# Optimization experiments

Measured on AMD Instinct MI355X. Metric: run time of the kernel, lower is better.

The kernel has to match this reference:

```python
"""Hybrid decoder trunk with Hymba-style parallel head groups: one inference step
for a prompt group and a sample group that share all weights.

Layer: h += W_o [NSA heads | GLA heads](RMSNorm(h)); h += SwiGLU(RMSNorm(h));
h += (p_l W_ple) * sigmoid(RMSNorm(h) W_pg).  Output: final RMSNorm.

Inputs
  x_prompt (BATCH, SEQ, D_MODEL), x_sample (DEC_BATCH, DEC_SEQ, D_MODEL)
  cache_nsa_kv (DEPTH, N_POOL_PAGES, PAGE_SIZE, 4, NSA_KV_HEADS, HEAD_DIM): paged rows
      [k_cmp, v_cmp, k_slc, v_slc] of the compressed and selected NSA branches
  cache_win_kv (DEPTH, DEC_BATCH, min(WINDOW, PAST_LEN), 2, NSA_KV_HEADS, HEAD_DIM):
      last rows [k_win, v_win] of the sliding-window branch
  state_gla (DEPTH, DEC_BATCH, GLA_HEADS, GLA_DK, GLA_DV)
  page_table (DEC_BATCH, PAST_LEN // PAGE_SIZE) int32
  p_prompt (DEPTH, BATCH, SEQ, D_PLE), p_sample (DEPTH, DEC_BATCH, DEC_SEQ, D_PLE)
Returns (y_prompt, y_sample, new_kv_prompt, new_kv_sample, new_win_prompt,
         new_win_sample, new_gla_prompt, new_gla_sample)
  y_prompt (BATCH, SEQ, D_MODEL), y_sample (DEC_BATCH, DEC_SEQ, D_MODEL)
  new_kv_prompt (DEPTH, BATCH, SEQ, 4, NSA_KV_HEADS, HEAD_DIM)
  new_kv_sample (DEPTH, DEC_BATCH, DEC_SEQ, 4, NSA_KV_HEADS, HEAD_DIM)
  new_win_prompt (DEPTH, BATCH, min(WINDOW, SEQ), 2, NSA_KV_HEADS, HEAD_DIM)
  new_win_sample (DEPTH, DEC_BATCH, min(WINDOW, PAST_LEN), 2, NSA_KV_HEADS, HEAD_DIM)
  new_gla_prompt (DEPTH, BATCH, GLA_HEADS, GLA_DK, GLA_DV)
  new_gla_sample (DEPTH, DEC_BATCH, GLA_HEADS, GLA_DK, GLA_DV)
"""
import math
import jax, jax.numpy as jnp
from jax import lax
import numpy as np

D_MODEL = 1024
BATCH = 4
SEQ = 4096
DEPTH = 1
DEC_BATCH = 32
DEC_SEQ = 4
PAST_LEN = 8192
PAGE_SIZE = 128

HEAD_DIM = 64
NSA_HEADS = 8
NSA_KV_HEADS = 2
NSA_GROUP = NSA_HEADS // NSA_KV_HEADS
CMP_LEN = 32
CMP_STRIDE = 16
CMP_RATIO = CMP_LEN // CMP_STRIDE
CMP_HIDDEN = 64
SLC_BLOCK = 64
SLC_RATIO = SLC_BLOCK // CMP_STRIDE
N_SELECT = 16
WINDOW = 512
Q_BLOCK = 128
N_KV_SLOTS = 6
GLA_HEADS = 4
GLA_DK = 64
GLA_DV = 128
GLA_LOWRANK = 16
GLA_NORMALIZER = 16.0
GLA_CHUNK = 32
N_BUCKETS = 32
MAX_DISTANCE = 128
D_FF = ((8 * D_MODEL + 767) // 768) * 256
D_PLE = 256
EPS = 1e-6
NEG_INF = -1e30
FORCED_SCORE = 1e9

NSA_Q_DIM = NSA_HEADS * HEAD_DIM
NSA_KV_DIM = N_KV_SLOTS * NSA_KV_HEADS * HEAD_DIM
NSA_GATE_DIM = 3 * NSA_HEADS
GLA_QK_DIM = GLA_HEADS * GLA_DK
GLA_V_DIM = GLA_HEADS * GLA_DV
MIX_WIDTH = NSA_Q_DIM + GLA_V_DIM
IN_SPLITS = (NSA_Q_DIM, NSA_KV_DIM, NSA_GATE_DIM, GLA_QK_DIM, GLA_QK_DIM, GLA_V_DIM, GLA_LOWRANK, GLA_V_DIM)
IN_DIM = sum(IN_SPLITS)


def rmsnorm(x, g):
    xf = x.astype(jnp.float32)
    xf = xf * lax.rsqrt(jnp.mean(xf * xf, axis=-1, keepdims=True) + EPS)
    return xf.astype(x.dtype) * g


def t5_bucket(dist):
    '''Causal T5 bucket of the distance t - s (int32).'''
    n = jnp.maximum(dist, 0)
    max_exact = N_BUCKETS // 2
    nf = jnp.maximum(n, 1).astype(jnp.float32)
    large = max_exact + (jnp.log(nf / max_exact) / math.log(MAX_DISTANCE / max_exact)
                         * (N_BUCKETS - max_exact)).astype(jnp.int32)
    large = jnp.minimum(large, N_BUCKETS - 1)
    return jnp.where(n < max_exact, n, large)


def split_projection(xn, w_in):
    '''Single combined input projection, columns partitioned among head groups.'''
    B, T, _ = xn.shape
    offs = np.cumsum(IN_SPLITS)[:-1].tolist()
    q_n, kv, gt, q_g, k_g, v_g, lr, g_g = jnp.split(xn @ w_in, offs, axis=-1)
    q_n = q_n.reshape(B, T, NSA_KV_HEADS, NSA_GROUP, HEAD_DIM)
    kv = kv.reshape(B, T, N_KV_SLOTS, NSA_KV_HEADS, HEAD_DIM)
    gt = jax.nn.sigmoid(gt).reshape(B, T, 3, NSA_KV_HEADS, NSA_GROUP, 1)
    q_g = q_g.reshape(B, T, GLA_HEADS, GLA_DK) * (GLA_DK ** -0.5)
    k_g = k_g.reshape(B, T, GLA_HEADS, GLA_DK)
    v_g = v_g.reshape(B, T, GLA_HEADS, GLA_DV)
    g_g = g_g.reshape(B, T, GLA_HEADS, GLA_DV)
    return q_n, kv, gt, q_g, k_g, v_g, lr, g_g


def compress_rows(rows, pe, w1, w2):
    '''NSA block compression phi: MLP over each length-CMP_LEN block (stride
    CMP_STRIDE) with intra-block position encoding. rows (B, T, G, HD) ->
    (B, n_cmp, G, HD), n_cmp = T // CMP_STRIDE - CMP_RATIO + 1.'''
    B, T, G, HD = rows.shape
    nb = T // CMP_STRIDE
    sub = rows[:, :nb * CMP_STRIDE].reshape(B, nb, CMP_STRIDE, G, HD)
    pe_r = pe.reshape(CMP_RATIO, CMP_STRIDE, HD)
    w1_r = w1.reshape(CMP_RATIO, CMP_STRIDE, HD, CMP_HIDDEN)
    n_cmp = nb - CMP_RATIO + 1
    h = sum(jnp.einsum('bnsgd,sdh->bngh', sub[:, j:j + n_cmp] + pe_r[j][:, None, :], w1_r[j])
            for j in range(CMP_RATIO))
    return jnp.einsum('bngh,hd->bngd', jax.nn.gelu(h), w2)


def nsa_query_block(q, pos, k_cmp, v_cmp, k_slc, v_slc, rel_bias):
    '''Compressed and selected NSA branches for one block of queries.
    q (B, Q, G, R, HD); pos (Q,) absolute positions; k_cmp/v_cmp (B, n_cmp, G, HD);
    k_slc/v_slc (B, G, n_slc, SLC_BLOCK, HD) raw rows grouped in selection blocks.'''
    B, Q, G, R, _ = q.shape
    scale = HEAD_DIM ** -0.5
    n_cmp = k_cmp.shape[1]
    n_slc = k_slc.shape[2]
    blk_end = jnp.arange(n_cmp, dtype=jnp.int32) * CMP_STRIDE + (CMP_LEN - 1)
    dist_c = pos[:, None] - blk_end[None, :]
    vis_c = (dist_c >= 0)[None, :, :, None, None]
    bias_c = rel_bias[t5_bucket(dist_c)].reshape(Q, n_cmp, G, R)
    s_c = jnp.einsum('bqgrd,bngd->bqngr', q, k_cmp).astype(jnp.float32) * scale + bias_c
    p_c = jax.nn.softmax(jnp.where(vis_c, s_c, NEG_INF), axis=2) * vis_c
    o_cmp = jnp.einsum('bqngr,bngd->bqgrd', p_c.astype(v_cmp.dtype), v_cmp)
    imp = jnp.swapaxes(p_c.sum(-1), 2, 3)
    lead = CMP_RATIO - 1
    total = SLC_RATIO * n_slc + lead
    imp = jnp.pad(imp, ((0, 0), (0, 0), (0, 0), (lead, total - lead - n_cmp)))
    span = SLC_RATIO * (n_slc - 1) + 1
    imp_slc = sum(imp[..., m - n + lead: m - n + lead + span: SLC_RATIO]
                  for m in range(SLC_RATIO) for n in range(CMP_RATIO))
    blk = jnp.arange(n_slc, dtype=jnp.int32)[None, :]
    cur = (pos // SLC_BLOCK)[:, None]
    vis_s = blk * SLC_BLOCK <= pos[:, None]
    forced = (blk == 0) | (blk == cur) | (blk == cur - 1)
    score = jnp.where(forced[None, :, None], FORCED_SCORE,
                      jnp.where(vis_s[None, :, None], imp_slc, -1.0))
    n_sel = min(N_SELECT, n_slc)
    _, idx = lax.top_k(score, n_sel)
    b_idx = jnp.arange(B)[:, None, None, None]
    g_idx = jnp.arange(G)[None, None, :, None]
    n_keys = n_sel * SLC_BLOCK
    ks = k_slc[b_idx, g_idx, idx].reshape(B, Q, G, n_keys, HEAD_DIM)
    vs = v_slc[b_idx, g_idx, idx].reshape(B, Q, G, n_keys, HEAD_DIM)
    key_pos = (idx[..., None] * SLC_BLOCK + jnp.arange(SLC_BLOCK, dtype=jnp.int32)).reshape(B, Q, G, n_keys)
    dist_s = pos[None, :, None, None] - key_pos
    table_g = rel_bias.reshape(N_BUCKETS, G, R).transpose(1, 0, 2)
    bias_s = table_g[g_idx, t5_bucket(dist_s)]
    s_s = jnp.einsum('bqgrd,bqgkd->bqgkr', q, ks).astype(jnp.float32) * scale + bias_s
    p_s = jax.nn.softmax(jnp.where((dist_s >= 0)[..., None], s_s, NEG_INF), axis=3)
    o_slc = jnp.einsum('bqgkr,bqgkd->bqgrd', p_s.astype(vs.dtype), vs)
    return o_cmp, o_slc


def nsa_global(q, pos, rows, cmp_pe, cmp_w1, cmp_w2, rel_bias, q_block):
    '''rows (B, T, 4, G, HD): raw [k_cmp, v_cmp, k_slc, v_slc] rows of positions 0..T-1.'''
    B, T = rows.shape[:2]
    k_cmp = compress_rows(rows[:, :, 0], cmp_pe[0], cmp_w1[0], cmp_w2[0])
    v_cmp = compress_rows(rows[:, :, 1], cmp_pe[1], cmp_w1[1], cmp_w2[1])
    n_slc = -(-T // SLC_BLOCK)
    slc = jnp.pad(rows[:, :, 2:4], ((0, 0), (0, n_slc * SLC_BLOCK - T), (0, 0), (0, 0), (0, 0)))
    slc = slc.reshape(B, n_slc, SLC_BLOCK, 2, NSA_KV_HEADS, HEAD_DIM).transpose(3, 0, 4, 1, 2, 5)
    Q = q.shape[1]
    nqb = Q // q_block
    qb = jnp.swapaxes(q.reshape(B, nqb, q_block, NSA_KV_HEADS, NSA_GROUP, HEAD_DIM), 0, 1)
    pb = pos.reshape(nqb, q_block)
    o_cmp, o_slc = lax.map(
        lambda a: nsa_query_block(a[0], a[1], k_cmp, v_cmp, slc[0], slc[1], rel_bias), (qb, pb))
    o_cmp = jnp.swapaxes(o_cmp, 0, 1).reshape(B, Q, NSA_KV_HEADS, NSA_GROUP, HEAD_DIM)
    o_slc = jnp.swapaxes(o_slc, 0, 1).reshape(B, Q, NSA_KV_HEADS, NSA_GROUP, HEAD_DIM)
    return o_cmp, o_slc


def window_attend(q, k, v, q_pos, k_pos, rel_bias):
    '''Sliding-window branch on banded blocks. q (B, N, Q, G, R, HD);
    k, v (B, N, K, G, HD); q_pos (N, Q); k_pos (N, K).'''
    B, N, Q, G, R, _ = q.shape
    K = k.shape[2]
    dist = q_pos[:, :, None] - k_pos[:, None, :]
    valid = ((dist >= 0) & (dist < WINDOW) & (k_pos[:, None, :] >= 0))[None, :, :, :, None, None]
    bias = rel_bias[t5_bucket(dist)].reshape(N, Q, K, G, R)
    s = jnp.einsum('bnqgrd,bnkgd->bnqkgr', q, k).astype(jnp.float32) * (HEAD_DIM ** -0.5) + bias
    p = jax.nn.softmax(jnp.where(valid, s, NEG_INF), axis=3)
    return jnp.einsum('bnqkgr,bnkgd->bnqgrd', p.astype(v.dtype), v)


def gla_chunked(q, k, v, log_a, s0):
    '''Per-token GLA recurrence S_t = diag(a_t) S_{t-1} + k_t^T v_t, o_t = q_t S_t,
    evaluated in chunks of GLA_CHUNK. q, k (B, T, H, DK); v (B, T, H, DV);
    log_a (B, T, H, DK) float32; s0 (B, H, DK, DV).'''
    B, T, H, _ = q.shape
    DV = v.shape[-1]
    C = min(GLA_CHUNK, T)
    nc = -(-T // C)
    pad = nc * C - T

    def blocks(a):
        a = jnp.pad(a.astype(jnp.float32), ((0, 0), (0, pad), (0, 0), (0, 0)))
        return jnp.swapaxes(a.reshape(B, nc, C, H, a.shape[-1]), 0, 1)

    causal = jnp.tril(jnp.ones((C, C), dtype=bool))

    def step(S, blk):
        qc, kc, vc, ac = blk
        b = jnp.cumsum(ac, axis=1)
        qe = qc * jnp.exp(b)
        ke = kc * jnp.exp(-b)
        att = jnp.where(causal, jnp.einsum('bihd,bjhd->bhij', qe, ke), 0.0)
        o = jnp.einsum('bhij,bjhv->bihv', att, vc) + jnp.einsum('bihd,bhdv->bihv', qe, S)
        b_last = b[:, -1]
        kd = kc * jnp.exp(b_last[:, None] - b)
        S = S * jnp.exp(b_last)[..., None] + jnp.einsum('bjhd,bjhv->bhdv', kd, vc)
        return S, o

    S, o = lax.scan(step, s0.astype(jnp.float32), (blocks(q), blocks(k), blocks(v), blocks(log_a)))
    o = jnp.swapaxes(o, 0, 1).reshape(B, nc * C, H, DV)[:, :T]
    return o, S


def gla_branch(q_g, k_g, v_g, lr, w_gk, b_gk, s0):
    B, T = q_g.shape[:2]
    log_a = jax.nn.log_sigmoid((lr @ w_gk + b_gk).astype(jnp.float32)) / GLA_NORMALIZER
    o, S = gla_chunked(q_g, k_g, v_g, log_a.reshape(B, T, GLA_HEADS, GLA_DK), s0)
    return o.astype(q_g.dtype), S


def mixer_output(o_cmp, o_slc, o_win, gates, o_gla, g_gla, gla_norm, w_o):
    B, T = o_cmp.shape[:2]
    o_nsa = (gates[:, :, 0] * o_cmp + gates[:, :, 1] * o_slc + gates[:, :, 2] * o_win).reshape(B, T, NSA_Q_DIM)
    o_g = (rmsnorm(o_gla, gla_norm) * jax.nn.silu(g_gla)).reshape(B, T, GLA_V_DIM)
    return jnp.concatenate([o_nsa, o_g], axis=-1) @ w_o


def mix_prompt(xn, w_in, cmp_pe, cmp_w1, cmp_w2, w_gk, b_gk, gla_norm, w_o, rel_bias):
    B, T, _ = xn.shape
    q_n, kv, gates, q_g, k_g, v_g, lr, g_g = split_projection(xn, w_in)
    pos = jnp.arange(T, dtype=jnp.int32)
    o_cmp, o_slc = nsa_global(q_n, pos, kv[:, :, :4], cmp_pe, cmp_w1, cmp_w2, rel_bias, min(Q_BLOCK, T))
    nb = T // Q_BLOCK
    nwb = WINDOW // Q_BLOCK
    wk = jnp.pad(kv[:, :, 4:], ((0, 0), (nwb * Q_BLOCK, 0), (0, 0), (0, 0), (0, 0)))
    wk = wk.reshape(B, nb + nwb, Q_BLOCK, 2, NSA_KV_HEADS, HEAD_DIM)
    band = jnp.concatenate([wk[:, j:j + nb] for j in range(nwb + 1)], axis=2)
    k_pos = (jnp.arange(nb, dtype=jnp.int32)[:, None] - nwb) * Q_BLOCK + jnp.arange((nwb + 1) * Q_BLOCK, dtype=jnp.int32)[None, :]
    o_win = window_attend(q_n.reshape(B, nb, Q_BLOCK, NSA_KV_HEADS, NSA_GROUP, HEAD_DIM),
                          band[:, :, :, 0], band[:, :, :, 1], pos.reshape(nb, Q_BLOCK), k_pos, rel_bias)
    o_win = o_win.reshape(B, T, NSA_KV_HEADS, NSA_GROUP, HEAD_DIM)
    s0 = jnp.zeros((B, GLA_HEADS, GLA_DK, GLA_DV), jnp.float32)
    o_gla, s_new = gla_branch(q_g, k_g, v_g, lr, w_gk, b_gk, s0)
    out = mixer_output(o_cmp, o_slc, o_win, gates, o_gla, g_g, gla_norm, w_o)
    keep = min(WINDOW, T)
    return out, kv[:, :, :4], kv[:, T - keep:, 4:], s_new


def mix_sample(xn, cache_kv, page_table, win_buf, s0, w_in, cmp_pe, cmp_w1, cmp_w2, w_gk, b_gk,
               gla_norm, w_o, rel_bias):
    B, Tn, _ = xn.shape
    q_n, kv, gates, q_g, k_g, v_g, lr, g_g = split_projection(xn, w_in)
    n_pages = page_table.shape[1]
    past_len = n_pages * cache_kv.shape[1]
    past = cache_kv[page_table].reshape(B, past_len, 4, NSA_KV_HEADS, HEAD_DIM)
    rows_full = jnp.concatenate([past, kv[:, :, :4].astype(past.dtype)], axis=1)
    pos = past_len + jnp.arange(Tn, dtype=jnp.int32)
    o_cmp, o_slc = nsa_global(q_n, pos, rows_full, cmp_pe, cmp_w1, cmp_w2, rel_bias, Tn)
    w_buf = win_buf.shape[1]
    win_full = jnp.concatenate([win_buf, kv[:, :, 4:].astype(win_buf.dtype)], axis=1)
    k_pos = past_len - w_buf + jnp.arange(w_buf + Tn, dtype=jnp.int32)
    o_win = window_attend(q_n[:, None], win_full[:, None, :, 0], win_full[:, None, :, 1],
                          pos[None], k_pos[None], rel_bias)[:, 0]
    o_gla, s_new = gla_branch(q_g, k_g, v_g, lr, w_gk, b_gk, s0)
    out = mixer_output(o_cmp, o_slc, o_win, gates, o_gla, g_g, gla_norm, w_o)
    return out, kv[:, :, :4], win_full[:, Tn:], s_new


def ffn_ple(h, p_l, norm_ffn, w_gate, w_up, w_down, w_ple, norm_ple, w_ple_gate):
    xn = rmsnorm(h, norm_ffn)
    h = h + (jax.nn.silu(xn @ w_gate) * (xn @ w_up)) @ w_down
    gate = jax.nn.sigmoid(rmsnorm(h, norm_ple) @ w_ple_gate)
    return h + (p_l @ w_ple) * gate


def setup_inputs(seed: int = 0) -> dict:
    key = jax.random.key(seed)
    ks = iter(jax.random.split(key, 32))
    nrm = lambda shape, s=1.0: jax.random.normal(next(ks), shape, jnp.float32) * s
    n_pages = PAST_LEN // PAGE_SIZE
    used = DEC_BATCH * n_pages
    n_pool = used + max(1, used // 4)
    w_buf = min(WINDOW, PAST_LEN)
    page_table = jax.random.permutation(next(ks), n_pool)[:used].reshape(DEC_BATCH, n_pages).astype(jnp.int32)
    return {
        'x_prompt': nrm((BATCH, SEQ, D_MODEL)),
        'x_sample': nrm((DEC_BATCH, DEC_SEQ, D_MODEL)),
        'cache_nsa_kv': nrm((DEPTH, n_pool, PAGE_SIZE, 4, NSA_KV_HEADS, HEAD_DIM)),
        'cache_win_kv': nrm((DEPTH, DEC_BATCH, w_buf, 2, NSA_KV_HEADS, HEAD_DIM)),
        'state_gla': nrm((DEPTH, DEC_BATCH, GLA_HEADS, GLA_DK, GLA_DV)),
        'page_table': page_table,
        'p_prompt': nrm((DEPTH, BATCH, SEQ, D_PLE)),
        'p_sample': nrm((DEPTH, DEC_BATCH, DEC_SEQ, D_PLE)),
        'norm_mix': 1.0 + nrm((DEPTH, D_MODEL), 0.1),
        'w_in': nrm((DEPTH, D_MODEL, IN_DIM), D_MODEL ** -0.5),
        'cmp_pe': nrm((DEPTH, 2, CMP_LEN, HEAD_DIM), 0.1),
        'cmp_w1': nrm((DEPTH, 2, CMP_LEN * HEAD_DIM, CMP_HIDDEN), (CMP_LEN * HEAD_DIM) ** -0.5),
        'cmp_w2': nrm((DEPTH, 2, CMP_HIDDEN, HEAD_DIM), CMP_HIDDEN ** -0.5),
        'w_gk': nrm((DEPTH, GLA_LOWRANK, GLA_QK_DIM), GLA_LOWRANK ** -0.5),
        'b_gk': nrm((DEPTH, GLA_QK_DIM), 0.1),
        'gla_norm': 1.0 + nrm((DEPTH, GLA_DV), 0.1),
        'w_o': nrm((DEPTH, MIX_WIDTH, D_MODEL), MIX_WIDTH ** -0.5),
        'norm_ffn': 1.0 + nrm((DEPTH, D_MODEL), 0.1),
        'w_gate': nrm((DEPTH, D_MODEL, D_FF), D_MODEL ** -0.5),
        'w_up': nrm((DEPTH, D_MODEL, D_FF), D_MODEL ** -0.5),
        'w_down': nrm((DEPTH, D_FF, D_MODEL), D_FF ** -0.5),
        'w_ple': nrm((DEPTH, D_PLE, D_MODEL), D_PLE ** -0.5),
        'norm_ple': 1.0 + nrm((DEPTH, D_MODEL), 0.1),
        'w_ple_gate': nrm((DEPTH, D_MODEL, D_MODEL), D_MODEL ** -0.5),
        'rel_bias': nrm((N_BUCKETS, NSA_HEADS), 0.5),
        'norm_final': 1.0 + nrm((D_MODEL,), 0.1),
    }


def reference(x_prompt, x_sample, cache_nsa_kv, cache_win_kv, state_gla, page_table, p_prompt, p_sample,
              norm_mix, w_in, cmp_pe, cmp_w1, cmp_w2, w_gk, b_gk, gla_norm, w_o, norm_ffn, w_gate, w_up,
              w_down, w_ple, norm_ple, w_ple_gate, rel_bias, norm_final):
    kv_p, kv_s, win_p, win_s, st_p, st_s = [], [], [], [], [], []
    h_p, h_s = x_prompt, x_sample
    for l in range(DEPTH):
        lw = (w_in[l], cmp_pe[l], cmp_w1[l], cmp_w2[l], w_gk[l], b_gk[l], gla_norm[l], w_o[l], rel_bias)
        fw = (norm_ffn[l], w_gate[l], w_up[l], w_down[l], w_ple[l], norm_ple[l], w_ple_gate[l])
        mix, rows, win, st = mix_prompt(rmsnorm(h_p, norm_mix[l]), *lw)
        h_p = ffn_ple(h_p + mix, p_prompt[l], *fw)
        kv_p.append(rows)
        win_p.append(win)
        st_p.append(st)
        mix, rows, win, st = mix_sample(rmsnorm(h_s, norm_mix[l]), cache_nsa_kv[l], page_table,
                                        cache_win_kv[l], state_gla[l], *lw)
        h_s = ffn_ple(h_s + mix, p_sample[l], *fw)
        kv_s.append(rows)
        win_s.append(win)
        st_s.append(st)
    y_prompt = rmsnorm(h_p, norm_final)
    y_sample = rmsnorm(h_s, norm_final)
    new_kv_prompt = jnp.stack(kv_p)
    new_kv_sample = jnp.stack(kv_s)
    new_win_prompt = jnp.stack(win_p)
    new_win_sample = jnp.stack(win_s)
    new_gla_prompt = jnp.stack(st_p)
    new_gla_sample = jnp.stack(st_s)
    return (y_prompt, y_sample, new_kv_prompt, new_kv_sample, new_win_prompt, new_win_sample, new_gla_prompt, new_gla_sample)
```

## Files before the change

kernel.hip:

```cpp
#include <hip/hip_runtime.h>
#include <cstdio>
#include <cstdint>

constexpr int DM = 1024, TP = 16384, TS = 128, MTOT = TP + TS, MPAD = 16640, SEQ = 4096, NBATCH = 4, DBATCH = 32, DSEQ = 4, PAST = 8192;
constexpr int NPROJ = 3072, DFF = 2816, DPLE = 256, NGU = 2 * DFF;
constexpr int C_QN = 0, C_KV = 512, C_WIN = 1024, C_GT = 1280, C_QG = 1304, C_KG = 1560, C_VG = 1816, C_LR = 2328, C_GG = 2344, NIN = 2856;
constexpr float EPS = 1e-6f;
constexpr size_t O_Y = 0, O_KV = (size_t)MTOT * 1024, O_WINP = O_KV + (size_t)MTOT * 512, O_WINS = O_WINP + 4 * 512 * 256,
                 O_GLAP = O_WINS + (size_t)32 * 512 * 256, O_GLAS = O_GLAP + 4 * 4 * 64 * 128, O_END = O_GLAS + (size_t)32 * 4 * 64 * 128;
namespace pg8 {
#define PG8_LAS __attribute__((address_space(3)))
typedef unsigned short bf16_t;
typedef short bf16x8 __attribute__((ext_vector_type(8)));
typedef float f32x4 __attribute__((ext_vector_type(4)));
typedef unsigned u32x4 __attribute__((ext_vector_type(4)));
constexpr int BM = 256, BK = 64, HALF = 128, HTB = HALF * BK * 2  , STAGE_BYTES = 8 * HTB, NXCD = 8, WGM = 8;

__host__ __device__ __forceinline__ int lds_byte(int r, int c) { const int st = (r >> 4) * 2 + (c >> 5), rr = r & 15, cc = c & 31, ob = rr * 64 + cc * 2; return st * 1024 + (ob ^ (((ob >> 9) & 1) << 5)); }
__host__ __device__ __forceinline__ void stage_rc(int b, int& R, int& C) { const int st = b / 1024, sb = b % 1024, swz = sb ^ (((sb >> 9) & 1) << 5); R = (st >> 1) * 16 + swz / 64; C = (st & 1) * 32 + (swz % 64) / 2; }
__host__ __device__ __forceinline__ int perm32(int rho) { const int n = rho >> 4, i = rho & 15; return 8 * (i >> 2) + 4 * n + (i & 3); }

struct Unit { int pm, pn; };
struct Gemm { const bf16_t* A; const bf16_t* Bt; int M, N, K; };

struct StaticOrder {
    int nM, nN, nwg, G, c;
    __host__ __device__ void init(int M, int N, int G_, int c_) { nM = M / BM; nN = N / BM; nwg = nM * nN; G = G_; c = c_; }
    __host__ __device__ bool next(int i, Unit& u) const {
        const long L = (long)i * G + c; if (L >= nwg) return false;
        int wgid = (int)L; { const int q = nwg / NXCD, r = nwg % NXCD, xcd = wgid % NXCD, off = wgid / NXCD; wgid = (xcd < r ? xcd * (q + 1) : r * (q + 1) + (xcd - r) * q) + off; }
        const int nig = WGM * nN, gid = wgid / nig, fm = gid * WGM, gsz = (nM - fm) < WGM ? (nM - fm) : WGM;
        u.pm = fm + ((wgid % nig) % gsz); u.pn = (wgid % nig) / gsz; return true;
    }
    __device__ __forceinline__ void a_ready(const Unit&) const {}
    __device__ __forceinline__ void done(const Unit&) const {}
};

__device__ __forceinline__ unsigned cvt_pk_bf16(float lo, float hi) { unsigned r; asm volatile("v_cvt_pk_bf16_f32 %0, %1, %2" : "=v"(r) : "v"(lo), "v"(hi)); return r; }

__device__ __forceinline__ u32x4 pack8(const f32x4 v0, const f32x4 v1) { u32x4 w; w.x = cvt_pk_bf16(v0[0], v0[1]); w.y = cvt_pk_bf16(v0[2], v0[3]); w.z = cvt_pk_bf16(v1[0], v1[1]); w.w = cvt_pk_bf16(v1[2], v1[3]); return w; }

struct EpiInProj {
    static constexpr bool PERM = true, AFTER_DRAIN = false;
    bf16_t* proj; float* out;
    __device__ __forceinline__ void operator()(const f32x4 (&acc)[2][2][4][2], const Unit& u, int wr, int wc, int fr, int fq) const {
        const int row0 = u.pm * BM + wr * 64 + fr, colb = u.pn * BM + wc * 32 + 8 * fq;
        const float sc = (u.pn < 2) ? 0.125f : 1.0f;
#pragma unroll
        for (int ai = 0; ai < 2; ++ai)
#pragma unroll
            for (int m = 0; m < 4; ++m) {
                const int r = row0 + ai * HALF + m * 16;
                if (r < MTOT) {
#pragma unroll
                    for (int bj = 0; bj < 2; ++bj) {
                        const int c = colb + bj * HALF;
                        const f32x4 v0 = acc[ai][bj][m][0] * sc, v1 = acc[ai][bj][m][1] * sc;
                        *(u32x4*)(proj + (size_t)r * NPROJ + c) = pack8(v0, v1);
                        if (u.pn == 2 || u.pn == 3) { float* o = out + O_KV + (size_t)r * 512 + (c - C_KV); *(f32x4*)o = v0; *(f32x4*)(o + 4) = v1; }
                        if (u.pn == 4) {
                            const int cc = c - C_WIN; float* o = nullptr;
                            if (r < TP) { const int pos = r & (SEQ - 1), b = r >> 12; if (pos >= SEQ - 512) o = out + O_WINP + ((size_t)(b * 512 + pos - (SEQ - 512)) * 256 + cc); }
                            else { const int rs = r - TP, b = rs >> 2, i = rs & 3; o = out + O_WINS + ((size_t)(b * 512 + 508 + i) * 256 + cc); }
                            if (o) { *(f32x4*)o = v0; *(f32x4*)(o + 4) = v1; }
                        }
                    }
                }
            }
    }
};
struct EpiResid {
    static constexpr bool PERM = true, AFTER_DRAIN = false;
    const float* baseA; const float* baseB;
    float* hout; bf16_t* hb; float* rowss;
    __device__ __forceinline__ void operator()(const f32x4 (&acc)[2][2][4][2], const Unit& u, int wr, int wc, int fr, int fq) const {
        const int row0 = u.pm * BM + wr * 64 + fr, colb = u.pn * BM + wc * 32 + 8 * fq;
#pragma unroll
        for (int ai = 0; ai < 2; ++ai)
#pragma unroll
            for (int m = 0; m < 4; ++m) {
                const int r = row0 + ai * HALF + m * 16;
                float ss = 0.f;
                if (r < MTOT) {
                    const float* bp = (r < TP) ? baseA + (size_t)r * 1024 : baseB + (size_t)(r - TP) * 1024;
#pragma unroll
                    for (int bj = 0; bj < 2; ++bj) {
                        const int c = colb + bj * HALF;
                        const f32x4 v0 = acc[ai][bj][m][0] + *(const f32x4*)(bp + c), v1 = acc[ai][bj][m][1] + *(const f32x4*)(bp + c + 4);
                        float* o = hout + (size_t)r * 1024 + c; *(f32x4*)o = v0; *(f32x4*)(o + 4) = v1;
                        *(u32x4*)(hb + (size_t)r * 1024 + c) = pack8(v0, v1);
                        ss += (v0[0] * v0[0] + v0[1] * v0[1]) + (v0[2] * v0[2] + v0[3] * v0[3]) + (v1[0] * v1[0] + v1[1] * v1[1]) + (v1[2] * v1[2] + v1[3] * v1[3]);
                    }
                }
                ss += __shfl_xor(ss, 16); ss += __shfl_xor(ss, 32);
                if (fq == 0 && r < MTOT) atomicAdd(rowss + r, ss);
            }
    }
};
struct EpiGateUp {
    static constexpr bool PERM = true, AFTER_DRAIN = false;
    bf16_t* act; const float* rowss;
    __device__ __forceinline__ void operator()(const f32x4 (&acc)[2][2][4][2], const Unit& u, int wr, int wc, int fr, int fq) const {
        const int row0 = u.pm * BM + wr * 64 + fr, colb = u.pn * HALF + wc * 32 + 8 * fq;
#pragma unroll
        for (int ai = 0; ai < 2; ++ai)
#pragma unroll
            for (int m = 0; m < 4; ++m) {
                const int r = row0 + ai * HALF + m * 16;
                if (r < MTOT) {
                    const float rstd = __builtin_amdgcn_rsqf(rowss[r] * (1.0f / 1024.0f) + EPS);
                    f32x4 o[2];
#pragma unroll
                    for (int n = 0; n < 2; ++n)
#pragma unroll
                        for (int e = 0; e < 4; ++e) { const float g = acc[ai][0][m][n][e] * rstd, up = acc[ai][1][m][n][e] * rstd; o[n][e] = g * up * __builtin_amdgcn_rcpf(1.0f + __expf(-g)); }
                    *(u32x4*)(act + (size_t)r * DFF + colb) = pack8(o[0], o[1]);
                }
            }
    }
};
struct EpiBf {
    static constexpr bool PERM = true, AFTER_DRAIN = false;
    bf16_t* O; int ldc;
    __device__ __forceinline__ void operator()(const f32x4 (&acc)[2][2][4][2], const Unit& u, int wr, int wc, int fr, int fq) const {
        const int row0 = u.pm * BM + wr * 64 + fr, colb = u.pn * BM + wc * 32 + 8 * fq;
#pragma unroll
        for (int ai = 0; ai < 2; ++ai)
#pragma unroll
            for (int m = 0; m < 4; ++m) {
                const int r = row0 + ai * HALF + m * 16;
                if (r < MTOT) {
#pragma unroll
                    for (int bj = 0; bj < 2; ++bj) *(u32x4*)(O + (size_t)r * ldc + colb + bj * HALF) = pack8(acc[ai][bj][m][0], acc[ai][bj][m][1]);
                }
            }
    }
};
struct EpiPleGate {
    static constexpr bool PERM = true, AFTER_DRAIN = false;
    const float* h2; const bf16_t* ple; const float* rowss2; float* y; float* rowss3;
    __device__ __forceinline__ void operator()(const f32x4 (&acc)[2][2][4][2], const Unit& u, int wr, int wc, int fr, int fq) const {
        const int row0 = u.pm * BM + wr * 64 + fr, colb = u.pn * BM + wc * 32 + 8 * fq;
#pragma unroll
        for (int ai = 0; ai < 2; ++ai)
#pragma unroll
            for (int m = 0; m < 4; ++m) {
                const int r = row0 + ai * HALF + m * 16;
                float ss = 0.f;
                if (r < MTOT) {
                    const float rstd = __builtin_amdgcn_rsqf(rowss2[r] * (1.0f / 1024.0f) + EPS);
#pragma unroll
                    for (int bj = 0; bj < 2; ++bj) {
                        const int c = colb + bj * HALF;
                        const u32x4 pw = *(const u32x4*)(ple + (size_t)r * 1024 + c);
                        const f32x4 b0 = *(const f32x4*)(h2 + (size_t)r * 1024 + c), b1 = *(const f32x4*)(h2 + (size_t)r * 1024 + c + 4);
                        float pv[8];
#pragma unroll
                        for (int e = 0; e < 4; ++e) { pv[2 * e] = __uint_as_float(pw[e] << 16); pv[2 * e + 1] = __uint_as_float(pw[e] & 0xffff0000u); }
                        f32x4 v0, v1;
#pragma unroll
                        for (int e = 0; e < 4; ++e) {
                            v0[e] = b0[e] + pv[e] * __builtin_amdgcn_rcpf(1.0f + __expf(-acc[ai][bj][m][0][e] * rstd));
                            v1[e] = b1[e] + pv[4 + e] * __builtin_amdgcn_rcpf(1.0f + __expf(-acc[ai][bj][m][1][e] * rstd));
                        }
                        float* o = y + (size_t)r * 1024 + c; *(f32x4*)o = v0; *(f32x4*)(o + 4) = v1;
                        ss += (v0[0] * v0[0] + v0[1] * v0[1]) + (v0[2] * v0[2] + v0[3] * v0[3]) + (v1[0] * v1[0] + v1[1] * v1[1]) + (v1[2] * v1[2] + v1[3] * v1[3]);
                    }
                }
                ss += __shfl_xor(ss, 16); ss += __shfl_xor(ss, 32);
                if (fq == 0 && r < MTOT) atomicAdd(rowss3 + r, ss);
            }
    }
};
template <class Epi, class Sched, bool ALIGN_EPI = false, bool SP2 = false>
__device__ __forceinline__ void gemm_phase(PG8_LAS unsigned char* lds, const Gemm g, const Sched& S, const Epi& E, const int tid) {
    const int wid = __builtin_amdgcn_readfirstlane(tid >> 6), lane = tid & 63, wr = wid >> 2, wc = wid & 3, fr = lane & 15, fq = lane >> 4;
    const int K = g.K, nt = K / BK;
    unsigned voffA[2], voffB[2];
#pragma unroll
    for (int i = 0; i < 2; ++i) { int R, C; stage_rc(tid * 16 + i * 8192, R, C); const int Rb = Epi::PERM ? ((R & ~31) + perm32(R & 31)) : R;
        voffA[i] = (unsigned)(R * K + C) * 2u; voffB[i] = (unsigned)(Rb * K + C) * 2u; }
    const size_t kstep = (size_t)(BK * 2);
    const size_t hstep = (size_t)HALF * K * 2;
    const size_t tstep = 2 * hstep;
    const unsigned ldsw = (unsigned)wid * 1024u;
    const int aoff = lds_byte(wr * 64 + fr, fq * 8), boff = lds_byte(wc * 32 + fr, fq * 8);
#define PG8_SA(b, h) (((b) * 2 + (h)) * HTB)
#define PG8_SB(b, h) ((4 + (b) * 2 + (h)) * HTB)
#define PG8_STAGE(bufoff, gbase, voff) do { _Pragma("unroll") for (int _i = 0; _i < 2; ++_i) \
        __builtin_amdgcn_global_load_lds((const unsigned*)((const char*)(gbase) + (voff)[_i]), (PG8_LAS unsigned*)(lds + (bufoff) + ldsw + _i * 8192), 16, 0, 0); } while (0)
#define PG8_LDA(dst, b, h) do { _Pragma("unroll") for (int m = 0; m < 4; ++m) _Pragma("unroll") for (int k = 0; k < 2; ++k) dst[m][k] = *(const PG8_LAS bf16x8*)(lds + PG8_SA(b, h) + aoff + m * 2048 + k * 1024); } while (0)
#define PG8_LDB(dst, b, h) do { _Pragma("unroll") for (int n = 0; n < 2; ++n) _Pragma("unroll") for (int k = 0; k < 2; ++k) dst[n][k] = *(const PG8_LAS bf16x8*)(lds + PG8_SB(b, h) + boff + n * 2048 + k * 1024); } while (0)
#define PG8_MMA(ai, bj, At, Bt) do { __builtin_amdgcn_s_setprio(1); _Pragma("unroll") for (int m = 0; m < 4; ++m) _Pragma("unroll") for (int n = 0; n < 2; ++n) _Pragma("unroll") for (int k = 0; k < 2; ++k) \
        acc[ai][bj][m][n] = __builtin_amdgcn_mfma_f32_16x16x32_bf16(Bt[n][k], At[m][k], acc[ai][bj][m][n], 0, 0, 0); __builtin_amdgcn_s_setprio(0); } while (0)
#define PG8_WAIT_V(n) asm volatile("s_waitcnt vmcnt(" #n ")" ::: "memory")
#define PG8_WAIT_L(n) asm volatile("s_waitcnt lgkmcnt(" #n ")" ::: "memory")
#define PG8_BAR __builtin_amdgcn_s_barrier()
#define PG8_SCHED __builtin_amdgcn_sched_barrier(0)
    Unit cur, nxt; int ui = 0;
    if (!S.next(0, cur)) return;
    f32x4 acc[2][2][4][2];
#pragma unroll
    for (int a = 0; a < 2; ++a)
#pragma unroll
        for (int b = 0; b < 2; ++b)
#pragma unroll
            for (int m = 0; m < 4; ++m)
#pragma unroll
                for (int n = 0; n < 2; ++n) acc[a][b][m][n] = (f32x4){0.f, 0.f, 0.f, 0.f};
    bf16x8 At[4][2], B0[2][2], B1[2][2];
    const char* cA = (const char*)g.A + (size_t)cur.pm * tstep; const char* cB = (const char*)g.Bt + (size_t)cur.pn * tstep;
    S.a_ready(cur);
    if constexpr (SP2) {
        PG8_STAGE(PG8_SB(0, 0), cB, voffB); PG8_STAGE(PG8_SB(0, 1), cB + hstep, voffB); PG8_STAGE(PG8_SA(0, 0), cA, voffA); PG8_STAGE(PG8_SA(0, 1), cA + hstep, voffA);
        if (wr == 1) PG8_BAR;
        PG8_WAIT_V(2); PG8_BAR;
        PG8_STAGE(PG8_SB(1, 0), cB + kstep, voffB); PG8_STAGE(PG8_SA(1, 0), cA + kstep, voffA); PG8_STAGE(PG8_SB(1, 1), cB + hstep + kstep, voffB);
        PG8_WAIT_V(6); PG8_BAR;
    } else {
        PG8_STAGE(PG8_SB(0, 0), cB, voffB); PG8_STAGE(PG8_SA(0, 0), cA, voffA); PG8_STAGE(PG8_SB(0, 1), cB + hstep, voffB); PG8_STAGE(PG8_SA(0, 1), cA + hstep, voffA);
        if (wr == 1) PG8_BAR;
        PG8_WAIT_V(4); PG8_BAR;
        PG8_STAGE(PG8_SB(1, 0), cB + kstep, voffB); PG8_STAGE(PG8_SA(1, 0), cA + kstep, voffA); PG8_STAGE(PG8_SB(1, 1), cB + hstep + kstep, voffB);
        PG8_WAIT_V(6); PG8_BAR;
    }
    for (;;) {
        const bool has_next = S.next(ui + 1, nxt);
        const char* nA = has_next ? (const char*)g.A + (size_t)nxt.pm * tstep : cA; const char* nB = has_next ? (const char*)g.Bt + (size_t)nxt.pn * tstep : cB;
        for (int t = 0; t < nt; t += 2) {
            const bool last = (t == nt - 2);
            const char* a1 = cA + (size_t)(t + 1) * kstep;
            const char* a2 = last ? nA : cA + (size_t)(t + 2) * kstep; const char* b2 = last ? nB : cB + (size_t)(t + 2) * kstep;
            const char* a3 = a2 + kstep; const char* b3 = b2 + kstep;
            if (last && has_next) S.a_ready(nxt);
            if constexpr (SP2) {
            PG8_LDB(B0, 0, 0); PG8_LDB(B1, 0, 1); PG8_SCHED; PG8_LDA(At, 0, 0); PG8_STAGE(PG8_SA(1, 1), a1 + hstep, voffA);
            PG8_WAIT_V(8); PG8_WAIT_L(0); PG8_BAR; PG8_MMA(0, 0, At, B0); PG8_MMA(0, 1, At, B1); PG8_BAR; PG8_SCHED;
            PG8_LDA(At, 0, 1); PG8_STAGE(PG8_SB(0, 0), b2, voffB); PG8_STAGE(PG8_SB(0, 1), b2 + hstep, voffB); PG8_STAGE(PG8_SA(0, 0), a2, voffA);
            PG8_WAIT_V(8); PG8_WAIT_L(0); PG8_BAR; PG8_MMA(1, 0, At, B0); PG8_MMA(1, 1, At, B1); PG8_BAR; PG8_SCHED;
            PG8_LDB(B0, 1, 0); PG8_LDB(B1, 1, 1); PG8_SCHED; PG8_LDA(At, 1, 0); PG8_STAGE(PG8_SA(0, 1), a2 + hstep, voffA);
            PG8_WAIT_V(8); PG8_WAIT_L(0); PG8_BAR; PG8_MMA(0, 0, At, B0); PG8_MMA(0, 1, At, B1); PG8_BAR; PG8_SCHED;
            PG8_LDA(At, 1, 1); PG8_STAGE(PG8_SB(1, 0), b3, voffB); PG8_STAGE(PG8_SB(1, 1), b3 + hstep, voffB); PG8_STAGE(PG8_SA(1, 0), a3, voffA);
            PG8_WAIT_V(8); PG8_WAIT_L(0); PG8_BAR; PG8_MMA(1, 0, At, B0); PG8_MMA(1, 1, At, B1); PG8_BAR; PG8_SCHED;
            } else {
            PG8_LDB(B0, 0, 0); PG8_SCHED; PG8_LDA(At, 0, 0); PG8_STAGE(PG8_SA(1, 1), a1 + hstep, voffA);
            PG8_WAIT_L(8); PG8_BAR; PG8_WAIT_L(0); PG8_MMA(0, 0, At, B0); PG8_BAR; PG8_SCHED;
            PG8_LDB(B1, 0, 1); PG8_STAGE(PG8_SB(0, 0), b2, voffB);
            PG8_BAR; PG8_WAIT_L(0); PG8_MMA(0, 1, At, B1); PG8_BAR;
            PG8_LDA(At, 0, 1); PG8_STAGE(PG8_SA(0, 0), a2, voffA);
            PG8_BAR; PG8_WAIT_L(0); PG8_MMA(1, 0, At, B0); PG8_BAR; PG8_SCHED;
            PG8_STAGE(PG8_SB(0, 1), b2 + hstep, voffB);
            PG8_WAIT_V(6); PG8_BAR; PG8_MMA(1, 1, At, B1); PG8_BAR;
            PG8_LDB(B0, 1, 0); PG8_SCHED; PG8_LDA(At, 1, 0); PG8_STAGE(PG8_SA(0, 1), a2 + hstep, voffA);
            PG8_WAIT_L(8); PG8_BAR; PG8_WAIT_L(0); PG8_MMA(0, 0, At, B0); PG8_BAR; PG8_SCHED;
            PG8_LDB(B1, 1, 1); PG8_STAGE(PG8_SB(1, 0), b3, voffB);
            PG8_BAR; PG8_WAIT_L(0); PG8_MMA(0, 1, At, B1); PG8_BAR;
            PG8_LDA(At, 1, 1); PG8_STAGE(PG8_SA(1, 0), a3, voffA);
            PG8_BAR; PG8_WAIT_L(0); PG8_MMA(1, 0, At, B0); PG8_BAR; PG8_SCHED;
            PG8_STAGE(PG8_SB(1, 1), b3 + hstep, voffB);
            PG8_WAIT_V(6); PG8_BAR; PG8_MMA(1, 1, At, B1); PG8_BAR;
            }
        }
        if constexpr (ALIGN_EPI) { if (wr == 0) PG8_BAR; }
        if constexpr (!Epi::AFTER_DRAIN) { E(acc, cur, wr, wc, fr, fq); S.done(cur); }
        if (!has_next) break;
#pragma unroll
        for (int a = 0; a < 2; ++a)
#pragma unroll
            for (int b = 0; b < 2; ++b)
#pragma unroll
                for (int m = 0; m < 4; ++m)
#pragma unroll
                    for (int n = 0; n < 2; ++n) acc[a][b][m][n] = (f32x4){0.f, 0.f, 0.f, 0.f};
        cur = nxt; cA = nA; cB = nB; ++ui;
        if constexpr (ALIGN_EPI) { if (wr == 1) PG8_BAR; }
    }
    PG8_WAIT_V(0);
    if constexpr (!ALIGN_EPI) { if (wr == 0) PG8_BAR; }
    PG8_BAR;
    if constexpr (Epi::AFTER_DRAIN) { E.fused(acc, cur, wr, wc, fr, fq, lds, wid, lane); S.done(cur); }
#undef PG8_SA
#undef PG8_SB
#undef PG8_STAGE
#undef PG8_LDA
#undef PG8_LDB
#undef PG8_MMA
#undef PG8_WAIT_V
#undef PG8_WAIT_L
#undef PG8_BAR
#undef PG8_SCHED
}
}


#define GAS __attribute__((address_space(1)))
#define LAS __attribute__((address_space(3)))
typedef unsigned short bf16;
typedef unsigned v4u __attribute__((ext_vector_type(4)));
typedef unsigned v2u __attribute__((ext_vector_type(2)));
typedef float f32x4 __attribute__((ext_vector_type(4)));
typedef float f32x2 __attribute__((ext_vector_type(2)));
typedef float f32x16 __attribute__((ext_vector_type(16)));
typedef short bf16x8 __attribute__((ext_vector_type(8)));
typedef short s16x4 __attribute__((ext_vector_type(4)));
typedef GAS unsigned gu32;
#define RLX_AGENT __ATOMIC_RELAXED, __HIP_MEMORY_SCOPE_AGENT
#define LDS_WAIT() asm volatile("s_waitcnt lgkmcnt(0)" ::: "memory")
#define VM_WAIT() asm volatile("s_waitcnt vmcnt(0)" ::: "memory")
__device__ __forceinline__ unsigned f2bf(float f) { unsigned u = __builtin_bit_cast(unsigned, f); return (u + 0x7fffu + ((u >> 16) & 1u)) >> 16; }
__device__ __forceinline__ unsigned pk2(float lo, float hi) { return f2bf(lo) | (f2bf(hi) << 16); }
__device__ __forceinline__ float bf2f(unsigned short h) { return __uint_as_float(((unsigned)h) << 16); }
__device__ __forceinline__ float bflo(unsigned w) { return __uint_as_float(w << 16); }
__device__ __forceinline__ float bfhi(unsigned w) { return __uint_as_float(w & 0xffff0000u); }

constexpr int NWAVES = 8;
constexpr size_t MiB = 1u << 20;
constexpr size_t WS_CTL = 0, CTL_ZERO_BYTES = 1 * MiB;
constexpr int CW_BAR = 4096;
constexpr size_t WS_ROWSS = 256 * 1024;
constexpr size_t WS_WIN = 2 * MiB;
constexpr size_t WS_WO = 8 * MiB;
constexpr size_t WS_WGU = 10 * MiB;
constexpr size_t WS_WDN = 21 * MiB;
constexpr size_t WS_WPG = 27 * MiB;
constexpr size_t WS_WPLE = 29 * MiB;
constexpr size_t WS_WC1 = 30 * MiB;
constexpr size_t WS_WC2 = 31 * MiB;
constexpr size_t WS_C1 = 31 * MiB + 65536;
constexpr size_t WS_KCP = 32 * MiB;
constexpr size_t WS_VCP = 33 * MiB;
constexpr size_t WS_KCS = 34 * MiB;
constexpr size_t WS_VCS = 38 * MiB;
constexpr size_t WS_DSC = 42 * MiB;
constexpr size_t WS_USC = 43 * MiB;
constexpr size_t WS_QB = 51 * MiB;
constexpr size_t WS_XN = 64 * MiB;
constexpr size_t WS_PPLE = 97 * MiB;
constexpr size_t WS_PROJ = 106 * MiB;
constexpr size_t WS_OWIN = 204 * MiB;
constexpr size_t WS_MIX = 221 * MiB;
constexpr size_t WS_OLOC = 254 * MiB;
constexpr size_t WS_H1 = 287 * MiB;
constexpr size_t WS_H1B = 353 * MiB;
constexpr size_t WS_ACT = 386 * MiB;
constexpr size_t WS_H2 = 476 * MiB;
constexpr size_t WS_H2B = 542 * MiB;
constexpr size_t WS_PLEB = 575 * MiB;
constexpr size_t WS_END = 608 * MiB;
constexpr int RING_BYTES = 131072;
constexpr int MISC_OFF = RING_BYTES + 320;
constexpr int LDS_BYTES = 163840;
#define XB_TMO      128
#define XB_XCNT(j)  (256  + 64 * (j))
#define XB_XSUB(j)  (1280 + 64 * (j))
#define XB_XGEN(j)  (2304 + 64 * (j))
#define XB_TOP      3328
#define XB_TOPGEN   3392
#define XCD_BAR_WORDS 3456
#define XB_SPIN_CAP (1u << 18)

__device__ __forceinline__ unsigned xb_ld(unsigned* p)              { return __hip_atomic_load(p, __ATOMIC_RELAXED, __HIP_MEMORY_SCOPE_AGENT); }
__device__ __forceinline__ unsigned xb_add(unsigned* p, unsigned v) { return __hip_atomic_fetch_add(p, v, __ATOMIC_RELAXED, __HIP_MEMORY_SCOPE_AGENT); }
__device__ __forceinline__ unsigned xb_xcc_id() { return (unsigned)__builtin_amdgcn_s_getreg((3 << 11) | 20) & 0xFu; }
#define XB_SPIN(cond, bar) do { unsigned _sp = 0; while (cond) { __builtin_amdgcn_s_sleep(1); \
    if ((++_sp & 255u) == 0u) { if (xb_ld(&(bar)[XB_TMO])) break; if (_sp > XB_SPIN_CAP) { atomicAdd(&(bar)[XB_TMO], 1u); break; } } } } while (0)

struct XcdBarrier {
    unsigned* bar; unsigned x;
    volatile LAS unsigned* st;
};

__device__ __forceinline__ XcdBarrier xcd_barrier_post(unsigned* bar, volatile LAS unsigned* st, const int tid) {
    XcdBarrier b; b.bar = bar; b.x = xb_xcc_id(); b.st = st;
    if (tid == 0) (void)xb_add(&bar[XB_XCNT(b.x)], 1u);
    return b;
}
__device__ __forceinline__ void xcd_barrier_complete(unsigned* bar, unsigned x, unsigned& nloc, unsigned& nx) {
    const unsigned G = gridDim.x * gridDim.y * gridDim.z;
    unsigned sum, cnt, mine, sp = 0u;
    for (;;) {
        sum = 0u; cnt = 0u; mine = 0u;
#pragma unroll
        for (unsigned j = 0; j < 16; ++j) { const unsigned c = xb_ld(&bar[XB_XCNT(j)]); sum += c; cnt += (c > 0u) ? 1u : 0u; mine = (j == x) ? c : mine; }
        if (sum == G) break;
        __builtin_amdgcn_s_sleep(1);
        if ((++sp & 255u) == 0u) { if (xb_ld(&bar[XB_TMO])) break; if (sp > XB_SPIN_CAP) { atomicAdd(&bar[XB_TMO], 1u); break; } }
    }
    nloc = mine > 0u ? mine : 1u; nx = cnt > 0u ? cnt : 1u;
}

__device__ __forceinline__ void xcd_barrier(const XcdBarrier& b, const int tid) {
    asm volatile("s_waitcnt vmcnt(0)" ::: "memory");
    __syncthreads();
    if (tid == 0) {
        unsigned* bar = b.bar;
        __builtin_amdgcn_s_waitcnt(0);
        unsigned nloc = b.st[0], nx = b.st[1];
        if (nloc == 0u) { xcd_barrier_complete(bar, b.x, nloc, nx); b.st[0] = nloc; b.st[1] = nx; }
        const unsigned old = xb_add(&bar[XB_XSUB(b.x)], 1u);
        const unsigned gen = old / nloc;
        if (old + 1u == (gen + 1u) * nloc) {
            __builtin_amdgcn_fence(__ATOMIC_RELEASE, "agent");
            asm volatile("s_waitcnt vmcnt(0)" ::: "memory");
            const unsigned og = xb_add(&bar[XB_TOP], 1u);
            const unsigned tg = og / nx;
            if (og + 1u == (tg + 1u) * nx) xb_add(&bar[XB_TOPGEN], 1u);
            else XB_SPIN(xb_ld(&bar[XB_TOPGEN]) == tg, bar);
            __builtin_amdgcn_fence(__ATOMIC_ACQUIRE, "agent");
            xb_add(&bar[XB_XGEN(b.x)], 1u);
            asm volatile("s_waitcnt vmcnt(0)" ::: "memory");
        } else {
            XB_SPIN(xb_ld(&bar[XB_XGEN(b.x)]) == gen, bar);
            __builtin_amdgcn_fence(__ATOMIC_ACQUIRE, "agent");
            asm volatile("s_waitcnt vmcnt(0)" ::: "memory");
        }
    }
    __syncthreads();
}

struct Args { const float* in[26]; float* out; unsigned char* ws; int ph_lo, ph_hi; };
struct Frame {
    LAS unsigned char* lds;
    int tid, lane, wave, vcu, G;
};
__device__ __forceinline__ int hw_lane() { int l; asm volatile("v_mbcnt_lo_u32_b32 %0, -1, 0\n\tv_mbcnt_hi_u32_b32 %0, -1, %0" : "=v"(l)); return l; }
__device__ __forceinline__ int opaque(int x) { asm volatile("" : "+v"(x)); return x; }
__device__ __forceinline__ float wave_sum(float v) {
#pragma unroll
    for (int o = 1; o < 64; o <<= 1) v += __shfl_xor(v, o);
    return v;
}
__device__ __forceinline__ void p0_tr_item(const float* W, int ldw, int K, int nsrc, int nblk, bf16* WT, int mode, const float* kscale, LAS float* scr, int item, int lane) {
    const int kb = item / nblk, nb = item % nblk, k0 = 64 * kb, n0 = 32 * nb;
    const int nn = n0 + (lane & 31);
#pragma unroll 8
    for (int i = 0; i < 32; ++i) { const int kk = 2 * i + (lane >> 5); float v = 0.f; if (nn < nsrc) { v = W[(size_t)(k0 + kk) * ldw + nn]; if (kscale) v *= kscale[k0 + kk]; } scr[kk * 33 + (lane & 31)] = v; }
    LDS_WAIT(); asm volatile("" ::: "memory");
    const int c = lane & 7;
#pragma unroll
    for (int j = 0; j < 4; ++j) { const int n = (lane >> 3) + 8 * j; const LAS float* s = scr + (8 * c) * 33 + n;
        v4u o; o.x = pk2(s[0 * 33], s[1 * 33]); o.y = pk2(s[2 * 33], s[3 * 33]); o.z = pk2(s[4 * 33], s[5 * 33]); o.w = pk2(s[6 * 33], s[7 * 33]);
        const int ng = n0 + n; const int drow = (mode == 0) ? ng : (256 * (ng >> 7) + (ng & 127) + (mode == 2 ? 128 : 0));
        *(GAS v4u*)(WT + (size_t)drow * K + k0 + 8 * c) = o; }
    LDS_WAIT(); asm volatile("" ::: "memory");
}
__device__ __forceinline__ void rms_row_to_bf16(const float* xrow, const float* g, bf16* orow, int lane) {
    const GAS f32x4* xr = (const GAS f32x4*)xrow + lane; const GAS f32x4* gr = (const GAS f32x4*)g + lane;
    f32x4 v[4]; float s = 0.f;
#pragma unroll
    for (int j = 0; j < 4; ++j) { v[j] = xr[64 * j]; s += (v[j].x * v[j].x + v[j].y * v[j].y) + (v[j].z * v[j].z + v[j].w * v[j].w); }
    const float rstd = 1.0f / sqrtf(wave_sum(s) * (1.f / DM) + EPS);
    GAS unsigned long long* o8 = (GAS unsigned long long*)orow + lane;
#pragma unroll
    for (int j = 0; j < 4; ++j) { const f32x4 gg = gr[64 * j];
        o8[64 * j] = (unsigned long long)pk2(v[j].x * rstd * gg.x, v[j].y * rstd * gg.y) | ((unsigned long long)pk2(v[j].z * rstd * gg.z, v[j].w * rstd * gg.w) << 32); }
}
__device__ __forceinline__ void p0_prologue(const Frame& F, const Args& A) {
    unsigned char* ws = A.ws;
    LAS float* scr = (LAS float*)(F.lds + F.wave * 16384);
    const int gw = F.vcu * NWAVES + F.wave, NGW = F.G * NWAVES, lane = F.lane;
    constexpr int I_IN = 16 * 96, I_O = 16 * 32, I_G = 16 * 88, I_D = 44 * 32, I_PG = 16 * 32, I_PL = 4 * 32, I_C1 = 128  , I_C2 = 2 * 1 * 2;
    constexpr int NITEMS = I_IN + I_O + 2 * I_G + I_D + I_PG + I_PL + I_C1 + I_C2;
    for (int it = gw; it < NITEMS; it += NGW) {
        int r = it;
        if (r < I_IN) { p0_tr_item(A.in[9], NIN, 1024, NIN, 96, (bf16*)(ws + WS_WIN), 0, nullptr, scr, r, lane); continue; } r -= I_IN;
        if (r < I_O) { p0_tr_item(A.in[16], 1024, 1024, 1024, 32, (bf16*)(ws + WS_WO), 0, nullptr, scr, r, lane); continue; } r -= I_O;
        if (r < I_G) { p0_tr_item(A.in[18], DFF, 1024, DFF, 88, (bf16*)(ws + WS_WGU), 1, A.in[17], scr, r, lane); continue; } r -= I_G;
        if (r < I_G) { p0_tr_item(A.in[19], DFF, 1024, DFF, 88, (bf16*)(ws + WS_WGU), 2, A.in[17], scr, r, lane); continue; } r -= I_G;
        if (r < I_D) { p0_tr_item(A.in[20], 1024, DFF, 1024, 32, (bf16*)(ws + WS_WDN), 0, nullptr, scr, r, lane); continue; } r -= I_D;
        if (r < I_PG) { p0_tr_item(A.in[23], 1024, 1024, 1024, 32, (bf16*)(ws + WS_WPG), 0, A.in[22], scr, r, lane); continue; } r -= I_PG;
        if (r < I_PL) { p0_tr_item(A.in[21], 1024, 256, 1024, 32, (bf16*)(ws + WS_WPLE), 0, nullptr, scr, r, lane); continue; } r -= I_PL;
        if (r < I_C1) {
#pragma unroll
            for (int q4 = 0; q4 < 4; ++q4) { const int ch = (r * 4 + q4) * 64 + lane; const int l = ch & 63, ks = (ch >> 6) & 63, ht = (ch >> 12) & 1, jj = (ch >> 13) & 1, slot = ch >> 14;
                const float* src = A.in[11] + ((size_t)slot * 2048 + jj * 1024 + 16 * ks + 8 * (l >> 5)) * 64 + 32 * ht + (l & 31);
                v4u o; o.x = pk2(src[0], src[64]); o.y = pk2(src[128], src[192]); o.z = pk2(src[256], src[320]); o.w = pk2(src[384], src[448]);
                *(GAS v4u*)((bf16*)(ws + WS_WC1) + (size_t)ch * 8) = o; }
            continue; } r -= I_C1;
        { const int slot = r / 2; p0_tr_item(A.in[12] + (size_t)slot * 64 * 64, 64, 64, 64, 2, (bf16*)(ws + WS_WC2) + (size_t)slot * 64 * 64, 0, nullptr, scr, r % 2, lane); }
    }
    if (F.vcu < 2) { const int slot = F.vcu; const float* pe = A.in[10] + slot * 2048 + F.wave * 256; const float* w1 = A.in[11] + (size_t)slot * 2048 * 64 + (size_t)F.wave * 256 * 64; float a = 0.f;
#pragma unroll 16
        for (int k = 0; k < 256; ++k) a += pe[k] * w1[k * 64 + lane];
        ((LAS float*)(F.lds + F.wave * 16384 + 12288))[lane] = a; __syncthreads();
        if (F.wave == 0) { float t = 0.f;
#pragma unroll
            for (int w = 0; w < 8; ++w) t += ((LAS float*)(F.lds + w * 16384 + 12288))[lane];
            ((float*)(ws + WS_C1))[slot * 64 + lane] = t; }
    }
    bf16* XN = (bf16*)(ws + WS_XN);
    for (int m = gw; m < MPAD; m += NGW) {
        if (m < MTOT) { const float* xr = (m < TP) ? A.in[0] + (size_t)m * DM : A.in[1] + (size_t)(m - TP) * DM; rms_row_to_bf16(xr, A.in[8], XN + (size_t)m * DM, lane); }
        else { GAS v4u* o = (GAS v4u*)(XN + (size_t)m * DM) + lane; o[0] = (v4u){0, 0, 0, 0}; o[64] = (v4u){0, 0, 0, 0}; }
    }
    bf16* PP = (bf16*)(ws + WS_PPLE);
    for (int m = gw; m < MPAD; m += NGW) {
        v2u o = (v2u){0, 0};
        if (m < MTOT) { const float* pr = (m < TP) ? A.in[6] + (size_t)m * DPLE : A.in[7] + (size_t)(m - TP) * DPLE; const f32x4 v = ((const GAS f32x4*)pr)[lane]; o.x = pk2(v.x, v.y); o.y = pk2(v.z, v.w); }
        ((GAS v2u*)(PP + (size_t)m * DPLE))[lane] = o;
        if (m >= MTOT) { GAS v4u* z = (GAS v4u*)((bf16*)(ws + WS_MIX) + (size_t)m * DM) + lane; z[0] = (v4u){0, 0, 0, 0}; z[64] = (v4u){0, 0, 0, 0}; }
    }
    for (int it = gw; it < DBATCH * 508; it += NGW) { const int b = it / 508, r = it % 508;
        ((GAS f32x4*)(A.out + O_WINS + (size_t)(b * 512 + r) * 256))[lane] = ((const GAS f32x4*)(A.in[3] + (size_t)(b * 512 + r + 4) * 256))[lane]; }
}

constexpr float LOG2E = 1.4426950408889634f;
typedef short v4i16_t __attribute__((ext_vector_type(4)));
__device__ __forceinline__ s16x4 vtr(LAS const unsigned char* p) { return __builtin_bit_cast(s16x4, __builtin_amdgcn_ds_read_tr16_b64_v4i16((LAS v4i16_t*)p)); }
__device__ __forceinline__ unsigned cvtpk(float lo, float hi) { typedef float f2 __attribute__((ext_vector_type(2))); typedef __bf16 b2 __attribute__((ext_vector_type(2))); f2 v = {lo, hi}; b2 b = __builtin_convertvector(v, b2); return __builtin_bit_cast(unsigned, b); }
__device__ __forceinline__ int t5_bucket(int n) {
    if (n < 16) return n;
    const int large = 16 + (int)(logf((float)n / 16.0f) / 2.0794415416798357f * 16.0f);
    return large < 31 ? large : 31;
}
constexpr int HI_BASE = 131072 + 512, AT_LUT = HI_BASE, HI_IMPA = AT_LUT + 4096, HI_IMPB = HI_IMPA + 2176, HI_SEL = HI_IMPB + 2176, HI_SCS = HI_SEL + 128, HI_TL = HI_SCS + 512, HI_XCH = HI_TL + 512, HI_END = HI_XCH + 8192;
constexpr int AT_K0 = 0, AT_V0 = 16384, AT_IMPA = 36864, AT_IMPB = AT_IMPA + 64 * 65 * 4 + 64, AT_SEL = AT_IMPB + 64 * 65 * 4 + 64, AT_MISC = AT_SEL + 1024, AT_QF = ((AT_MISC + 4096 + 1023) / 1024) * 1024, AT_END = AT_QF + 32768;
struct AttnLane {
    int koff;
    int kx;
    int voff0, voff1;
    int r32, h;
};
__device__ __forceinline__ AttnLane attn_lane(int lane) {
    AttnLane L; L.r32 = lane & 31; L.h = lane >> 5; L.koff = L.r32 * 128; L.kx = (L.r32 >> 1) & 7;
    const int i16 = lane & 15, q = i16 >> 2, p = i16 & 3, g1 = (lane >> 4) & 1;
    const int base = (4 * L.h + q) * 128 + g1 * 32 + (p >> 1) * 16 + (p & 1) * 8;
    L.voff0 = base + ((q >> 1) * 64); L.voff1 = base + (((q >> 1) ^ 1) * 64);
    return L;
}
__device__ __forceinline__ void attn_fill_lut(LAS float* lut, const float* rel_bias, int tid) {
    for (int e = tid; e < 1024; e += NWAVES * 64) { const int dist = e >> 3, hd = e & 7; lut[e] = rel_bias[t5_bucket(dist) * 8 + hd] * LOG2E; }
}
__device__ __forceinline__ void attn_commit(LAS unsigned char* kb, LAS unsigned char* vb, int tid, v4u k, v4u v) {
    const int row = tid >> 3, ch = tid & 7;
    *(LAS v4u*)(kb + row * 128 + ((ch ^ ((row >> 1) & 7)) << 4)) = k;
    *(LAS v4u*)(vb + row * 128 + ((ch ^ (((row >> 1) & 1) << 2)) << 4)) = v;
}
__device__ __forceinline__ f32x16 attn_qk(LAS const unsigned char* kb, int hf, const AttnLane& L, const bf16x8 (&qf)[4]) {
    f32x16 s = {};
#pragma unroll
    for (int ks = 0; ks < 4; ++ks) { const bf16x8 kf = *(LAS const bf16x8*)(kb + hf * 4096 + L.koff + (((2 * ks + L.h) ^ L.kx) << 4)); s = __builtin_amdgcn_mfma_f32_32x32x16_bf16(kf, qf[ks], s, 0, 0, 0); }
    return s;
}
__device__ __forceinline__ void attn_pv(LAS const unsigned char* vb, int hf, const AttnLane& L, const f32x16& p, f32x16 (&o)[2]) {
#pragma unroll
    for (int s = 0; s < 2; ++s) {
        v4u pw; pw.x = cvtpk(p[8 * s + 0], p[8 * s + 1]); pw.y = cvtpk(p[8 * s + 2], p[8 * s + 3]); pw.z = cvtpk(p[8 * s + 4], p[8 * s + 5]); pw.w = cvtpk(p[8 * s + 6], p[8 * s + 7]);
        const bf16x8 pb = __builtin_bit_cast(bf16x8, pw);
        const int rb = (32 * hf + 16 * s) * 128;
        { const s16x4 lo = vtr(vb + rb + L.voff0), hi = vtr(vb + rb + 1024 + L.voff0); const bf16x8 vf = {lo[0], lo[1], lo[2], lo[3], hi[0], hi[1], hi[2], hi[3]};
          o[0] = __builtin_amdgcn_mfma_f32_32x32x16_bf16(vf, pb, o[0], 0, 0, 0); }
        { const s16x4 lo = vtr(vb + rb + L.voff1), hi = vtr(vb + rb + 1024 + L.voff1); const bf16x8 vf = {lo[0], lo[1], lo[2], lo[3], hi[0], hi[1], hi[2], hi[3]};
          o[1] = __builtin_amdgcn_mfma_f32_32x32x16_bf16(vf, pb, o[1], 0, 0, 0); }
    }
}
__device__ __forceinline__ float max16(const f32x16& a) {
    float m0 = fmaxf(fmaxf(a[0], a[1]), fmaxf(a[2], a[3])), m1 = fmaxf(fmaxf(a[4], a[5]), fmaxf(a[6], a[7])), m2 = fmaxf(fmaxf(a[8], a[9]), fmaxf(a[10], a[11])), m3 = fmaxf(fmaxf(a[12], a[13]), fmaxf(a[14], a[15]));
    return fmaxf(fmaxf(m0, m1), fmaxf(m2, m3));
}
__device__ __forceinline__ float sum16(const f32x16& a) {
    return ((a[0] + a[1]) + (a[2] + a[3])) + ((a[4] + a[5]) + (a[6] + a[7])) + (((a[8] + a[9]) + (a[10] + a[11])) + ((a[12] + a[13]) + (a[14] + a[15])));
}
__device__ __forceinline__ float xmax32(float v) { const auto rr = __builtin_amdgcn_permlane32_swap(__float_as_uint(v), __float_as_uint(v), false, false); return fmaxf(__uint_as_float(rr[0]), __uint_as_float(rr[1])); }
__device__ __forceinline__ float xsum32(float v) { const auto rr = __builtin_amdgcn_permlane32_swap(__float_as_uint(v), __float_as_uint(v), false, false); return __uint_as_float(rr[0]) + __uint_as_float(rr[1]); }
__device__ __forceinline__ void attn_softmax_pv(LAS const unsigned char* vb, const AttnLane& L, f32x16& t0, f32x16& t1, float& m, float& lh, f32x16 (&o)[2]) {
    const float tm = xmax32(fmaxf(max16(t0), max16(t1)));
    if (__any(tm > m + 8.0f)) {
        const float mn = fmaxf(m, tm), mu0 = (mn == -INFINITY) ? 0.f : mn;
        const float alpha = __builtin_amdgcn_exp2f(m - mu0);
#pragma unroll
        for (int r = 0; r < 16; ++r) { o[0][r] *= alpha; o[1][r] *= alpha; }
        lh *= alpha; m = mn;
    }
    const float mu = (m == -INFINITY) ? 0.f : m;
#pragma unroll
    for (int r = 0; r < 16; ++r) { t0[r] = __builtin_amdgcn_exp2f(t0[r] - mu); t1[r] = __builtin_amdgcn_exp2f(t1[r] - mu); }
    lh += sum16(t0) + sum16(t1);
    attn_pv(vb, 0, L, t0, o); attn_pv(vb, 1, L, t1, o);
}
#define KEYIDX(hf, reg, h) (32 * (hf) + ((reg) & 3) + 8 * ((reg) >> 2) + 4 * (h))
__device__ __forceinline__ void score_far(f32x16& t0, f32x16& t1, float cb) {
#pragma unroll
    for (int r = 0; r < 16; ++r) { t0[r] = fmaf(t0[r], LOG2E, cb); t1[r] = fmaf(t1[r], LOG2E, cb); }
}
__device__ __forceinline__ void score_near1(f32x16& t, int hf, int h, LAS const float* lut, int hd, int dbase, int dstep, int dmax, int klim, bool colok) {
#pragma unroll
    for (int r = 0; r < 16; ++r) {
        const int ki = KEYIDX(hf, r, h); const int dist = dbase - dstep * ki; const int di = dist < 0 ? 0 : (dist > 127 ? 127 : dist); const float bv = lut[di * 8 + hd];
        const bool ok = colok && dist >= 0 && dist < dmax && ki < klim; const float v = fmaf(t[r], LOG2E, bv); t[r] = ok ? v : -INFINITY; }
}
__device__ __forceinline__ void score_near(f32x16& t0, f32x16& t1, int h, LAS const float* lut, int hd, int dbase, int dstep, int dmax, int klim, bool colok) {
    score_near1(t0, 0, h, lut, hd, dbase, dstep, dmax, klim, colok);
    __builtin_amdgcn_sched_barrier(0);
    score_near1(t1, 1, h, lut, hd, dbase, dstep, dmax, klim, colok);
    __builtin_amdgcn_sched_barrier(0);
}

__device__ __forceinline__ void win_unit(const Frame& F, const Args& A, LAS unsigned char* sh, int b, int g, int qb) {
    const bf16* PROJ = (const bf16*)(A.ws + WS_PROJ);
    const int lane = opaque(F.lane), w = F.wave, tid = w * 64 + lane;
    const AttnLane L = attn_lane(lane);
    const int tq = 64 * qb + 8 * w + (L.r32 >> 2), hd = g * 4 + (L.r32 & 3);
    const size_t tokq = (size_t)b * SEQ + tq;
    bf16x8 qf[4];
#pragma unroll
    for (int ks = 0; ks < 4; ++ks) qf[ks] = *(const bf16x8*)(PROJ + tokq * NPROJ + C_QN + hd * 64 + 16 * ks + 8 * L.h);
    LAS const float* lut = (LAS const float*)(sh + AT_LUT);
    const float bfar = lut[127 * 8 + hd];
    const int kt0 = qb >= 8 ? qb - 8 : 0, nt = qb - kt0 + 1;
    const int srow = tid >> 3, sch = tid & 7;
    const bf16* ksrc = PROJ + ((size_t)b * SEQ + srow) * NPROJ + C_WIN + g * 64 + sch * 8;
    v4u kr, vr;
    kr = *(const v4u*)(ksrc + (size_t)(64 * kt0) * NPROJ); vr = *(const v4u*)(ksrc + (size_t)(64 * kt0) * NPROJ + 128);
    __syncthreads();
    attn_commit(sh + AT_K0, sh + AT_V0, tid, kr, vr);
    __syncthreads();
    float m = -INFINITY, l = 0.f; f32x16 o[2]; o[0] = f32x16{}; o[1] = f32x16{};
    for (int it = 0; it < nt; ++it) {
        const int kt = kt0 + it, buf = it & 1;
        if (it + 1 < nt) { kr = *(const v4u*)(ksrc + (size_t)(64 * (kt + 1)) * NPROJ); vr = *(const v4u*)(ksrc + (size_t)(64 * (kt + 1)) * NPROJ + 128); }
        LAS const unsigned char* kb = sh + AT_K0 + buf * 8192; LAS const unsigned char* vb = sh + AT_V0 + buf * 8192;
        f32x16 t0 = attn_qk(kb, 0, L, qf), t1 = attn_qk(kb, 1, L, qf);
        if (kt <= qb - 3 && kt >= qb - 7) score_far(t0, t1, bfar);
        else score_near(t0, t1, L.h, lut, hd, tq - 64 * kt, 1, 512, 64, true);
        attn_softmax_pv(vb, L, t0, t1, m, l, o);
        if (it + 1 < nt) attn_commit(sh + AT_K0 + (buf ^ 1) * 8192, sh + AT_V0 + (buf ^ 1) * 8192, tid, kr, vr);
        __syncthreads();
    }
    const float rl = 1.0f / xsum32(l);
    bf16* dst = (bf16*)(A.ws + WS_OWIN) + tokq * 512 + hd * 64;
#pragma unroll
    for (int dt = 0; dt < 2; ++dt)
#pragma unroll
        for (int rq = 0; rq < 4; ++rq) { v2u wv; wv.x = cvtpk(o[dt][4 * rq] * rl, o[dt][4 * rq + 1] * rl); wv.y = cvtpk(o[dt][4 * rq + 2] * rl, o[dt][4 * rq + 3] * rl);
            *(v2u*)(dst + 32 * dt + 8 * rq + 4 * L.h) = wv; }
}

__device__ __forceinline__ void nsa_unit(const Frame& F, const Args& A, LAS unsigned char* sh, int b, int g, int qb) {
    const bf16* PROJ = (const bf16*)(A.ws + WS_PROJ);
    const int lane = opaque(F.lane), w = F.wave, tid = w * 64 + lane;
    const AttnLane L = attn_lane(lane);
    const int qloc = 8 * w + (L.r32 >> 2);
    const int tq = 64 * qb + qloc, hd = g * 4 + (L.r32 & 3);
    const size_t tokq = (size_t)b * SEQ + tq;
    LAS bf16x8* qlds = (LAS bf16x8*)(sh + AT_QF) + tid;
    __syncthreads();
#pragma unroll
    for (int ks = 0; ks < 4; ++ks) qlds[ks * 512] = *(const bf16x8*)(PROJ + tokq * NPROJ + C_QN + hd * 64 + 16 * ks + 8 * L.h);
#define NSA_LOADQ() bf16x8 qf[4]; _Pragma("unroll") for (int ks = 0; ks < 4; ++ks) qf[ks] = qlds[ks * 512]
    LAS const float* lut = (LAS const float*)(sh + AT_LUT);
    const float bfar = lut[127 * 8 + hd];
    LAS float* impA = (LAS float*)(sh + AT_IMPA); LAS float* impB = (LAS float*)(sh + AT_IMPB);
    LAS unsigned long long* selm = (LAS unsigned long long*)(sh + AT_SEL);
    const int srow = tid >> 3, sch = tid & 7;
    v4u kr, vr;
    const int nct = (4 * qb + 3 + 63) >> 6;
    const bf16* kcs = (const bf16*)(A.ws + WS_KCP) + ((size_t)(b * 256 + srow) * 2 + g) * 64 + sch * 8;
    const bf16* vcs = (const bf16*)(A.ws + WS_VCP) + ((size_t)(b * 256 + srow) * 2 + g) * 64 + sch * 8;
    __syncthreads();
    for (int e = tid; e < 64 * 65; e += NWAVES * 64) { impA[e] = 0.f; impB[e] = 0.f; }
    float mc = -INFINITY, lc = 0.f;
    f32x16 oc[2]; oc[0] = f32x16{}; oc[1] = f32x16{};
#pragma unroll 1
    for (int pass = 0; pass < 2; ++pass) {
        kr = *(const v4u*)(kcs); vr = *(const v4u*)(vcs);
        __syncthreads();
        attn_commit(sh + AT_K0, sh + AT_V0, tid, kr, vr);
        __syncthreads();
        const float mu = (mc == -INFINITY) ? 0.f : mc, il = lc > 0.f ? 1.0f / lc : 0.f;
#pragma unroll 1
        for (int ct = 0; ct < nct; ++ct) {
            const int buf = ct & 1;
            if (ct + 1 < nct) { kr = *(const v4u*)(kcs + (size_t)(64 * (ct + 1)) * 128); vr = *(const v4u*)(vcs + (size_t)(64 * (ct + 1)) * 128); }
            LAS const unsigned char* kb = sh + AT_K0 + buf * 8192; LAS const unsigned char* vb = sh + AT_V0 + buf * 8192;
            NSA_LOADQ();
            f32x16 t0 = attn_qk(kb, 0, L, qf), t1 = attn_qk(kb, 1, L, qf);
            score_near(t0, t1, L.h, lut, hd, tq - 31 - 1024 * ct, 16, 1 << 30, 255 - 64 * ct, true);
            if (pass == 0) {
                const float tm = xmax32(fmaxf(max16(t0), max16(t1)));
                const float mn = fmaxf(mc, tm), mu0 = (mn == -INFINITY) ? 0.f : mn;
                const float alpha = __builtin_amdgcn_exp2f(mc - mu0);
                float ps = 0.f;
#pragma unroll
                for (int r = 0; r < 16; ++r) ps += __builtin_amdgcn_exp2f(t0[r] - mu0) + __builtin_amdgcn_exp2f(t1[r] - mu0);
                ps = xsum32(ps);
                lc = lc * alpha + ps; mc = mn;
            } else {
#pragma unroll
                for (int r = 0; r < 16; ++r) { t0[r] = __builtin_amdgcn_exp2f(t0[r] - mu) * il; t1[r] = __builtin_amdgcn_exp2f(t1[r] - mu) * il; }
                attn_pv(vb, 0, L, t0, oc); attn_pv(vb, 1, L, t1, oc);
#pragma unroll
                for (int hf = 0; hf < 2; ++hf) {
                    float x[16];
#pragma unroll
                    for (int r = 0; r < 16; ++r) { float v = hf ? t1[r] : t0[r]; v += __shfl_xor(v, 1); v += __shfl_xor(v, 2); x[r] = v; }
                    if ((L.r32 & 3) == 0) {
#pragma unroll
                        for (int rq = 0; rq < 4; ++rq) { const int jq = 16 * ct + 8 * hf + 2 * rq + L.h;
                            impA[qloc * 65 + jq] = 2.0f * (x[4 * rq] + x[4 * rq + 1] + x[4 * rq + 2]) + x[4 * rq + 3];
                            impB[qloc * 65 + jq + 1] = x[4 * rq + 3]; }
                    }
                }
            }
            if (ct + 1 < nct) attn_commit(sh + AT_K0 + (buf ^ 1) * 8192, sh + AT_V0 + (buf ^ 1) * 8192, tid, kr, vr);
            __syncthreads();
        }
    }
#pragma unroll 1
    for (int qi = 0; qi < 8; ++qi) {
        const int q = 8 * w + qi;
        unsigned long long mk;
        if (qb < 16) mk = (2ull << qb) - 1ull;
        else {
            const bool forced = (lane == 0) || (lane == qb) || (lane == qb - 1);
            const float sc = forced ? 1e9f : (lane <= qb ? impA[q * 65 + lane] + impB[q * 65 + lane] : -1.0f);
            int rank = 0;
#pragma unroll 8
            for (int jj = 0; jj < 64; ++jj) { const float ov = __uint_as_float(__builtin_amdgcn_readlane(__float_as_uint(sc), jj)); rank += ((ov > sc) || (ov == sc && jj < lane)) ? 1 : 0; }
            mk = __ballot(rank < 16 && lane <= qb);
        }
        if (lane == 0) selm[q] = mk;
    }
    __syncthreads();
    const unsigned long long mysel = selm[qloc];
    unsigned long long um = 0ull;
#pragma unroll 8
    for (int q_ = 0; q_ < 64; ++q_) um |= selm[q_];
    um = ((unsigned long long)__builtin_amdgcn_readfirstlane((unsigned)(um >> 32)) << 32) | (unsigned long long)__builtin_amdgcn_readfirstlane((unsigned)um);
    const bf16* ksrc = PROJ + ((size_t)b * SEQ + srow) * NPROJ + C_KV + 2 * 128 + g * 64 + sch * 8;
    float m = -INFINITY, l = 0.f; f32x16 o[2]; o[0] = f32x16{}; o[1] = f32x16{};
    int j = __builtin_ctzll(um); um &= um - 1;
    kr = *(const v4u*)(ksrc + (size_t)(64 * j) * NPROJ); vr = *(const v4u*)(ksrc + (size_t)(64 * j) * NPROJ + 128);
    attn_commit(sh + AT_K0, sh + AT_V0, tid, kr, vr);
    __syncthreads();
    int buf = 0;
#pragma unroll 1
    for (;;) {
        const int jn = um ? __builtin_ctzll(um) : -1; um &= um - 1;
        if (jn >= 0) { kr = *(const v4u*)(ksrc + (size_t)(64 * jn) * NPROJ); vr = *(const v4u*)(ksrc + (size_t)(64 * jn) * NPROJ + 128); }
        LAS const unsigned char* kb = sh + AT_K0 + buf * 8192; LAS const unsigned char* vb = sh + AT_V0 + buf * 8192;
        const bool selj = (mysel >> j) & 1ull;
        if (__any(selj)) {
            NSA_LOADQ();
            f32x16 t0 = attn_qk(kb, 0, L, qf), t1 = attn_qk(kb, 1, L, qf);
            if (j <= qb - 3) score_far(t0, t1, selj ? bfar : -INFINITY);
            else score_near(t0, t1, L.h, lut, hd, tq - 64 * j, 1, 1 << 30, 64, selj);
            attn_softmax_pv(vb, L, t0, t1, m, l, o);
        }
        if (jn >= 0) attn_commit(sh + AT_K0 + (buf ^ 1) * 8192, sh + AT_V0 + (buf ^ 1) * 8192, tid, kr, vr);
        __syncthreads();
        if (jn < 0) break;
        j = jn; buf ^= 1;
    }
    const bf16* gp = PROJ + tokq * NPROJ + C_GT + hd;
    const float g0 = 1.0f / (1.0f + __expf(-bf2f(gp[0]))), g1 = 1.0f / (1.0f + __expf(-bf2f(gp[8]))), g2 = 1.0f / (1.0f + __expf(-bf2f(gp[16])));
    const float rl = g1 / xsum32(l);
    const bf16* ow = (const bf16*)(A.ws + WS_OWIN) + tokq * 512 + hd * 64;
    bf16* dst = (bf16*)(A.ws + WS_MIX) + tokq * 1024 + hd * 64;
#pragma unroll
    for (int dt = 0; dt < 2; ++dt)
#pragma unroll
        for (int rq = 0; rq < 4; ++rq) { const int d0 = 32 * dt + 8 * rq + 4 * L.h; const v2u wv = *(const v2u*)(ow + d0);
            const float a0 = g0 * oc[dt][4 * rq] + rl * o[dt][4 * rq] + g2 * bflo(wv.x), a1 = g0 * oc[dt][4 * rq + 1] + rl * o[dt][4 * rq + 1] + g2 * bfhi(wv.x);
            const float a2 = g0 * oc[dt][4 * rq + 2] + rl * o[dt][4 * rq + 2] + g2 * bflo(wv.y), a3 = g0 * oc[dt][4 * rq + 3] + rl * o[dt][4 * rq + 3] + g2 * bfhi(wv.y);
            v2u ov; ov.x = cvtpk(a0, a1); ov.y = cvtpk(a2, a3); *(v2u*)(dst + d0) = ov; }
}
#undef NSA_LOADQ

__device__ __forceinline__ v4u pack_f32x8(const float* p) { const f32x4 a = *(const f32x4*)p, b = *(const f32x4*)(p + 4); v4u w; w.x = pk2(a.x, a.y); w.y = pk2(a.z, a.w); w.z = pk2(b.x, b.y); w.w = pk2(b.z, b.w); return w; }
__device__ __forceinline__ void samp_load(const Args& A, int mode, int tile, int b, int g, int srow, int sch, v4u& kr, v4u& vr) {
    const bf16* PROJ = (const bf16*)(A.ws + WS_PROJ);
    kr = (v4u){0, 0, 0, 0}; vr = (v4u){0, 0, 0, 0};
    if (mode == 0) {
        const size_t off = ((size_t)(b * 512 + 64 * tile + srow) * 2 + g) * 64 + sch * 8;
        kr = *(const v4u*)((const bf16*)(A.ws + WS_KCS) + off); vr = *(const v4u*)((const bf16*)(A.ws + WS_VCS) + off);
    } else if (mode == 1) {
        if (tile < 128) { const int page = ((const int*)A.in[5])[b * 64 + (tile >> 1)]; const int row = (tile & 1) * 64 + srow;
            const float* p = A.in[2] + ((size_t)(page * 128 + row) * 4 + 2) * 128 + g * 64 + sch * 8; kr = pack_f32x8(p); vr = pack_f32x8(p + 128); }
        else if (srow < 4) { const bf16* p = PROJ + (size_t)(TP + b * 4 + srow) * NPROJ + C_KV + 2 * 128 + g * 64 + sch * 8; kr = *(const v4u*)p; vr = *(const v4u*)(p + 128); }
    } else {
        const int idx = 64 * tile + srow;
        if (idx < 512) { const float* p = A.in[3] + ((size_t)(b * 512 + idx) * 2) * 128 + g * 64 + sch * 8; kr = pack_f32x8(p); vr = pack_f32x8(p + 128); }
        else if (idx < 516) { const bf16* p = PROJ + (size_t)(TP + b * 4 + idx - 512) * NPROJ + C_WIN + g * 64 + sch * 8; kr = *(const v4u*)p; vr = *(const v4u*)(p + 128); }
    }
}
__device__ __forceinline__ void samp_stage_tile(const Args& A, int mode, int tile, int b, int g, int lane, LAS unsigned char* kb, LAS unsigned char* vb) {
#pragma unroll 1
    for (int i0 = 0; i0 < 8; i0 += 2) {
        v4u kr[2], vr[2];
#pragma unroll
        for (int i = 0; i < 2; ++i) samp_load(A, mode, tile, b, g, (lane >> 3) + 8 * (i0 + i), lane & 7, kr[i], vr[i]);
#pragma unroll
        for (int i = 0; i < 2; ++i) { const int row = (lane >> 3) + 8 * (i0 + i), ch = lane & 7;
            *(LAS v4u*)(kb + row * 128 + ((ch ^ ((row >> 1) & 7)) << 4)) = kr[i];
            *(LAS v4u*)(vb + row * 128 + ((ch ^ (((row >> 1) & 1) << 2)) << 4)) = vr[i]; }
    }
}
__device__ __forceinline__ void samp_unit(const Frame& F, const Args& A, LAS unsigned char* sh, int b, int g) {
    const bf16* PROJ = (const bf16*)(A.ws + WS_PROJ);
    const int lane = opaque(F.lane), w = F.wave, tid = w * 64 + lane;
    const AttnLane L = attn_lane(lane);
    const bool colok = L.r32 < 16;
    const int qi = (L.r32 >> 2) & 3, hd = g * 4 + (L.r32 & 3);
    const int pos = PAST + qi;
    const size_t tokq = (size_t)TP + b * 4 + qi;
    LAS unsigned char* kb = sh + w * 16384; LAS unsigned char* vb = kb + 8192;
    LAS float* lut = (LAS float*)(sh + AT_LUT);
    LAS float* impA = (LAS float*)(sh + HI_IMPA); LAS float* impB = (LAS float*)(sh + HI_IMPB);
    LAS unsigned long long* selm = (LAS unsigned long long*)(sh + HI_SEL);
    LAS float* scs = (LAS float*)(sh + HI_SCS);
    LAS int* tlist = (LAS int*)(sh + HI_TL);
    LAS float* xch = (LAS float*)(sh + HI_XCH);
    bf16x8 qf[4];
#pragma unroll
    for (int ks = 0; ks < 4; ++ks) qf[ks] = *(const bf16x8*)(PROJ + tokq * NPROJ + C_QN + hd * 64 + 16 * ks + 8 * L.h);
    const float bfar = lut[127 * 8 + hd];
    __syncthreads();
    for (int e = tid; e < 4 * 132; e += NWAVES * 64) { impA[e] = 0.f; impB[e] = 0.f; }
    f32x16 oc[2]; oc[0] = f32x16{}; oc[1] = f32x16{};
    {
        samp_stage_tile(A, 0, w, b, g, lane, kb, vb);
        f32x16 t0 = attn_qk(kb, 0, L, qf), t1 = attn_qk(kb, 1, L, qf);
        score_near(t0, t1, L.h, lut, hd, pos - 31 - 1024 * w, 16, 1 << 30, 511 - 64 * w, colok);
        const float tm = xmax32(fmaxf(max16(t0), max16(t1)));
        xch[(w * 64 + lane) * 4] = tm;
        __syncthreads();
        float M = -INFINITY;
#pragma unroll
        for (int ww = 0; ww < 8; ++ww) M = fmaxf(M, xch[(ww * 64 + lane) * 4]);
        const float mu = (M == -INFINITY) ? 0.f : M;
#pragma unroll
        for (int r = 0; r < 16; ++r) { t0[r] = __builtin_amdgcn_exp2f(t0[r] - mu); t1[r] = __builtin_amdgcn_exp2f(t1[r] - mu); }
        const float ps = xsum32(sum16(t0) + sum16(t1));
        xch[(w * 64 + lane) * 4 + 1] = ps;
        __syncthreads();
        float Lc = 0.f;
#pragma unroll
        for (int ww = 0; ww < 8; ++ww) Lc += xch[(ww * 64 + lane) * 4 + 1];
        const float il = Lc > 0.f ? 1.0f / Lc : 0.f;
#pragma unroll
        for (int r = 0; r < 16; ++r) { t0[r] *= il; t1[r] *= il; }
        attn_pv(vb, 0, L, t0, oc); attn_pv(vb, 1, L, t1, oc);
#pragma unroll
        for (int hf = 0; hf < 2; ++hf) {
            float x[16];
#pragma unroll
            for (int r = 0; r < 16; ++r) { float v = hf ? t1[r] : t0[r]; v += __shfl_xor(v, 1); v += __shfl_xor(v, 2); x[r] = v; }
            if ((L.r32 & 3) == 0 && colok) {
#pragma unroll
                for (int rq = 0; rq < 4; ++rq) { const int jq = 16 * w + 8 * hf + 2 * rq + L.h;
                    impA[qi * 132 + jq] = 2.0f * (x[4 * rq] + x[4 * rq + 1] + x[4 * rq + 2]) + x[4 * rq + 3];
                    impB[qi * 132 + jq + 1] = x[4 * rq + 3]; }
            }
        }
    }
    __syncthreads();
    if (w == 0) {
        unsigned long long ulo = 0ull, uhi = 0ull;
#pragma unroll 1
        for (int q = 0; q < 4; ++q) {
            const int j0 = lane, j1 = lane + 64;
            const float s0 = (j0 == 0) ? 1e9f : impA[q * 132 + j0] + impB[q * 132 + j0];
            const float s1 = (j1 == 127) ? 1e9f : impA[q * 132 + j1] + impB[q * 132 + j1];
            scs[j0] = s0; scs[j1] = s1;
            LDS_WAIT(); asm volatile("" ::: "memory");
            int r0 = 0, r1 = 0;
#pragma unroll 8
            for (int jj = 0; jj < 128; ++jj) { const float ov = scs[jj]; r0 += ((ov > s0) || (ov == s0 && jj < j0)) ? 1 : 0; r1 += ((ov > s1) || (ov == s1 && jj < j1)) ? 1 : 0; }
            const unsigned long long mlo = __ballot(r0 < 15), mhi = __ballot(r1 < 15);
            if (lane == 0) { selm[2 * q] = mlo; selm[2 * q + 1] = mhi; }
            ulo |= mlo; uhi |= mhi;
            LDS_WAIT(); asm volatile("" ::: "memory");
        }
        if (lane == 0) { int n = 0; for (int j = 0; j < 64; ++j) if ((ulo >> j) & 1ull) tlist[1 + n++] = j; for (int j = 0; j < 64; ++j) if ((uhi >> j) & 1ull) tlist[1 + n++] = 64 + j; tlist[1 + n++] = 128; tlist[0] = n; }
    }
    __syncthreads();
    const unsigned long long mylo = selm[2 * qi], myhi = selm[2 * qi + 1];
    const int nsel = tlist[0];
    const bf16* gp = PROJ + tokq * NPROJ + C_GT + hd;
    const float g0 = 1.0f / (1.0f + __expf(-bf2f(gp[0]))), g1 = 1.0f / (1.0f + __expf(-bf2f(gp[8]))), g2 = 1.0f / (1.0f + __expf(-bf2f(gp[16])));
#pragma unroll
    for (int r = 0; r < 16; ++r) { oc[0][r] *= g0; oc[1][r] *= g0; }
#pragma unroll 1
    for (int br = 0; br < 2; ++br) {
        const int nt = br == 0 ? nsel : 9;
        float m = -INFINITY, l = 0.f; f32x16 o[2]; o[0] = f32x16{}; o[1] = f32x16{};
#pragma unroll 1
        for (int it = w; it < nt; it += 8) {
            const int j = br == 0 ? tlist[1 + it] : it;
            samp_stage_tile(A, 1 + br, j, b, g, lane, kb, vb);
            f32x16 t0 = attn_qk(kb, 0, L, qf), t1 = attn_qk(kb, 1, L, qf);
            if (br == 0) {
                const bool selj = colok && (j >= 128 ? true : (j < 64 ? ((mylo >> j) & 1ull) : ((myhi >> (j - 64)) & 1ull)));
                if (j <= 125) score_far(t0, t1, selj ? bfar : -INFINITY);
                else score_near(t0, t1, L.h, lut, hd, pos - 64 * j, 1, 1 << 30, 64, selj);
            } else score_near(t0, t1, L.h, lut, hd, pos - (PAST - 512 + 64 * j), 1, 512, 516 - 64 * j, colok);
            attn_softmax_pv(vb, L, t0, t1, m, l, o);
        }
        l = xsum32(l);
        xch[(w * 64 + lane) * 4 + 2] = m; xch[(w * 64 + lane) * 4 + 3] = l;
        __syncthreads();
        float M = -INFINITY;
#pragma unroll
        for (int ww = 0; ww < 8; ++ww) M = fmaxf(M, xch[(ww * 64 + lane) * 4 + 2]);
        float Lt = 0.f;
#pragma unroll
        for (int ww = 0; ww < 8; ++ww) { const float mw = xch[(ww * 64 + lane) * 4 + 2]; Lt += (mw == -INFINITY) ? 0.f : xch[(ww * 64 + lane) * 4 + 3] * __builtin_amdgcn_exp2f(mw - M); }
        const float sc = (m == -INFINITY || !(Lt > 0.f)) ? 0.f : (br == 0 ? g1 : g2) * __builtin_amdgcn_exp2f(m - M) / Lt;
#pragma unroll
        for (int r = 0; r < 16; ++r) { oc[0][r] += sc * o[0][r]; oc[1][r] += sc * o[1][r]; }
        __syncthreads();
    }
    { LAS float* part = (LAS float*)kb;
#pragma unroll
      for (int r = 0; r < 16; ++r) { part[r * 64 + lane] = oc[0][r]; part[(16 + r) * 64 + lane] = oc[1][r]; } }
    __syncthreads();
    if (w == 0 && colok) {
        float res[32];
#pragma unroll
        for (int r = 0; r < 32; ++r) { float a = 0.f;
#pragma unroll
            for (int ww = 0; ww < 8; ++ww) a += ((LAS const float*)(sh + ww * 16384))[r * 64 + lane];
            res[r] = a; }
        bf16* dst = (bf16*)(A.ws + WS_MIX) + tokq * 1024 + hd * 64;
#pragma unroll
        for (int dt = 0; dt < 2; ++dt)
#pragma unroll
            for (int rq = 0; rq < 4; ++rq) { const int d0 = 32 * dt + 8 * rq + 4 * L.h;
                v2u ov; ov.x = cvtpk(res[16 * dt + 4 * rq], res[16 * dt + 4 * rq + 1]); ov.y = cvtpk(res[16 * dt + 4 * rq + 2], res[16 * dt + 4 * rq + 3]); *(v2u*)(dst + d0) = ov; }
    }
}

__device__ __forceinline__ float gelu_tanh(float x) { const float u = 0.7978845608028654f * (x + 0.044715f * x * x * x); const float t = 1.0f - 2.0f / (1.0f + __expf(2.0f * u)); return 0.5f * x * (1.0f + t); }
constexpr int CM_X = 0, CM_SB = 2064  , CM_H = 32 * CM_SB + 1024, CM_HCOL = 272  , CM_HT = 32 * CM_HCOL, CM_END = CM_H + 4 * CM_HT;
constexpr int NCU_P = 4 * 2 * 2 * 9, NCU_S = 32 * 2 * 2 * 17;
__device__ __forceinline__ int cmp_decode(int u) { if (u < NCU_S) return (1 << 20) | ((u / 68) << 12) | (((u / 34) & 1) << 9) | (((u / 17) & 1) << 8) | (u % 17); const int j = u - NCU_S; return ((j / 36) << 12) | (((j / 18) & 1) << 9) | (((j / 9) & 1) << 8) | (j % 9); }
#define CU_SAMPLE(c) ((c) >> 20)
#define CU_B(c) (((c) >> 12) & 255)
#define CU_SLOT(c) (((c) >> 9) & 1)
#define CU_G(c) (((c) >> 8) & 1)
#define CU_GRP(c) ((c) & 255)
__device__ __forceinline__ void cmp_issue(const Args& A, const int c, int tid, v4u (&R)[16]) {
    if (CU_SAMPLE(c)) {
        const float* cache = A.in[2]; const int* pt = (const int*)A.in[5] + CU_B(c) * 64;
#pragma unroll
        for (int i = 0; i < 16; ++i) { const int q = tid + 512 * i, row = q >> 4, pc = q & 15; int p = 16 * 31 * CU_GRP(c) + row; p = p < PAST ? p : PAST - 1;
            const int page = pt[p >> 7];
            R[i] = *(const v4u*)(cache + ((size_t)(page * 128 + (p & 127)) * 4 + CU_SLOT(c)) * 128 + CU_G(c) * 64 + pc * 4); }
    } else {
        const bf16* PROJ = (const bf16*)(A.ws + WS_PROJ);
#pragma unroll
        for (int i = 0; i < 8; ++i) { const int q = tid + 512 * i, row = q >> 3, pc = q & 7; int p = 16 * 31 * CU_GRP(c) + row; p = p < SEQ ? p : SEQ - 1;
            R[i] = *(const v4u*)(PROJ + ((size_t)CU_B(c) * SEQ + p) * NPROJ + C_KV + CU_SLOT(c) * 128 + CU_G(c) * 64 + pc * 8); }
#pragma unroll
        for (int i = 8; i < 16; ++i) R[i] = (v4u){0u, 0u, 0u, 0u};
    }
}
__device__ __forceinline__ void cmp_commit(LAS unsigned char* sh, const int c, int tid, const v4u (&R)[16]) {
    if (CU_SAMPLE(c)) {
#pragma unroll
        for (int i = 0; i < 16; ++i) { const int q = tid + 512 * i, row = q >> 4, pc = q & 15;
            v2u w; w.x = pk2(__uint_as_float(R[i].x), __uint_as_float(R[i].y)); w.y = pk2(__uint_as_float(R[i].z), __uint_as_float(R[i].w));
            *(LAS v2u*)(sh + CM_X + (row >> 4) * CM_SB + (row & 15) * 128 + pc * 8) = w; }
    } else {
#pragma unroll
        for (int i = 0; i < 8; ++i) { const int q = tid + 512 * i, row = q >> 3, pc = q & 7; *(LAS v4u*)(sh + CM_X + (row >> 4) * CM_SB + (row & 15) * 128 + pc * 16) = R[i]; }
    }
}
__device__ __forceinline__ void cmp_phase(const Frame& F, const Args& A, LAS unsigned char* sh) {
    const int lane = opaque(F.lane), w = F.wave, tid = w * 64 + lane, r32 = lane & 31, h = lane >> 5;
    const int j = w & 1, ht = (w >> 1) & 1, kh = w >> 2;
    v4u R[16];
    int u = F.vcu;
    if (u >= NCU_S + NCU_P) return;
    int cu = cmp_decode(u);
    cmp_issue(A, cu, tid, R);
    for (;;) {
        __syncthreads();
        cmp_commit(sh, cu, tid, R);
        __syncthreads();
        const int cur = cu;
        const int un = u + F.G; const bool more = un < NCU_S + NCU_P;
        cu = cmp_decode(more ? un : u); cmp_issue(A, cu, tid, R);
        { const bf16* wf = (const bf16*)(A.ws + WS_WC1) + ((size_t)(((CU_SLOT(cur) * 2 + j) * 2 + ht) * 64 + 32 * kh) * 64 + lane) * 8;
          LAS const unsigned char* xb = sh + CM_X + r32 * CM_SB + h * 16;
          f32x16 acc = {};
#pragma unroll 8
          for (int k2 = 0; k2 < 32; ++k2) { const int ks = 32 * kh + k2; const bf16x8 af = *(const bf16x8*)(wf + (size_t)k2 * 512);
              const bf16x8 bf = *(LAS const bf16x8*)(xb + (ks >> 2) * 128 + (ks & 3) * 32);
              acc = __builtin_amdgcn_mfma_f32_32x32x16_bf16(af, bf, acc, 0, 0, 0); }
          LAS unsigned char* hb = sh + CM_H + (j * 2 + kh) * CM_HT + r32 * CM_HCOL + (32 * ht + 4 * h) * 4;
#pragma unroll
          for (int rq = 0; rq < 4; ++rq) *(LAS f32x4*)(hb + 32 * rq) = (f32x4){acc[4 * rq], acc[4 * rq + 1], acc[4 * rq + 2], acc[4 * rq + 3]}; }
        __syncthreads();
        if (w < 2) {
            const float* c1p = (const float*)(A.ws + WS_C1) + CU_SLOT(cur) * 64;
            const bf16* W2 = (const bf16*)(A.ws + WS_WC2) + (size_t)CU_SLOT(cur) * 64 * 64;
            const int i1 = r32 < 31 ? r32 + 1 : 31;
            f32x16 oo = {};
#pragma unroll
            for (int ks = 0; ks < 4; ++ks) {
                const int hid0 = 16 * ks + 8 * h; float xv[8];
#pragma unroll
                for (int e4 = 0; e4 < 2; ++e4) {
                    const f32x4 a0 = *(LAS const f32x4*)(sh + CM_H + 0 * CM_HT + r32 * CM_HCOL + (hid0 + 4 * e4) * 4), a1 = *(LAS const f32x4*)(sh + CM_H + 1 * CM_HT + r32 * CM_HCOL + (hid0 + 4 * e4) * 4);
                    const f32x4 b0 = *(LAS const f32x4*)(sh + CM_H + 2 * CM_HT + i1 * CM_HCOL + (hid0 + 4 * e4) * 4), b1 = *(LAS const f32x4*)(sh + CM_H + 3 * CM_HT + i1 * CM_HCOL + (hid0 + 4 * e4) * 4);
                    const f32x4 cc = *(const f32x4*)(c1p + hid0 + 4 * e4);
#pragma unroll
                    for (int e = 0; e < 4; ++e) xv[4 * e4 + e] = gelu_tanh((a0[e] + a1[e]) + (b0[e] + b1[e]) + cc[e]);
                }
                v4u pw; pw.x = cvtpk(xv[0], xv[1]); pw.y = cvtpk(xv[2], xv[3]); pw.z = cvtpk(xv[4], xv[5]); pw.w = cvtpk(xv[6], xv[7]);
                const bf16x8 af = *(const bf16x8*)(W2 + (size_t)(32 * w + r32) * 64 + hid0);
                oo = __builtin_amdgcn_mfma_f32_32x32x16_bf16(af, __builtin_bit_cast(bf16x8, pw), oo, 0, 0, 0);
            }
            const int nsb = CU_SAMPLE(cur) ? 512 : 256, sb = 31 * CU_GRP(cur) + r32;
            if (r32 < 31 && sb < nsb - 1) {
                bf16* dst = (bf16*)(A.ws + (CU_SAMPLE(cur) ? (CU_SLOT(cur) ? WS_VCS : WS_KCS) : (CU_SLOT(cur) ? WS_VCP : WS_KCP))) + ((size_t)(CU_B(cur) * nsb + sb) * 2 + CU_G(cur)) * 64 + 32 * w + 4 * h;
#pragma unroll
                for (int rq = 0; rq < 4; ++rq) { v2u wv; wv.x = cvtpk(oo[4 * rq], oo[4 * rq + 1]); wv.y = cvtpk(oo[4 * rq + 2], oo[4 * rq + 3]); *(v2u*)(dst + 8 * rq) = wv; }
            }
        }
        if (!more) break;
        u = un;
    }
}

__device__ __forceinline__ float log_sigmoid(float x) { return fminf(x, 0.f) - __logf(1.0f + __expf(-fabsf(x))); }
constexpr int G_QE = 0, G_KE = 8192, G_KDT = 16384, G_V = 24576, G_ST = 40960, G_LR = 73728, G_SEG = 77824, G_DEC = 79872, G_END = 80128;
__device__ __forceinline__ int sw128(int row, int ch) { return row * 128 + ((ch ^ ((row >> 1) & 7)) << 4); }

__device__ __forceinline__ void gla_local(const Frame& F, const Args& A, LAS unsigned char* sh, int unit) {
    const int b = unit >> 6, hh = (unit >> 4) & 3, sc = unit & 15;
    const int lane = opaque(F.lane), w = F.wave, tid = w * 64 + lane, r32 = lane & 31, h = lane >> 5;
    const bf16* PROJ = (const bf16*)(A.ws + WS_PROJ);
    const size_t tok0 = (size_t)b * SEQ + 256 * sc;
    const int c = lane;
    float wg[16];
#pragma unroll
    for (int r = 0; r < 16; ++r) wg[r] = A.in[13][r * 256 + hh * 64 + c];
    const float bg = A.in[14][hh * 64 + c];
    float Bprev = 0.f;
    const int dvt = w >> 1, it = w & 1;
    f32x16 accS = {};
    const int i16 = lane & 15, tq = i16 >> 2, tp = i16 & 3, g1 = (lane >> 4) & 1;
    const int vcol = ((4 * (dvt ^ tq) + 2 * g1 + (tp >> 1)) << 4) + (tp & 1) * 8;
    __syncthreads();
#pragma unroll 1
    for (int n = 0; n < 4; ++n) {
        const size_t tb = tok0 + 64 * n;
        { const int trow = tid >> 3, pr = tid & 7; const unsigned lw = *(const unsigned*)(PROJ + (tb + trow) * NPROJ + C_LR + 2 * pr);
          LAS float* lr = (LAS float*)(sh + G_LR); lr[trow * 16 + 2 * pr] = bflo(lw); lr[trow * 16 + 2 * pr + 1] = bfhi(lw);
#pragma unroll
          for (int k2 = 0; k2 < 2; ++k2) { const int ch = pr * 2 + k2; const v4u vv = *(const v4u*)(PROJ + (tb + trow) * NPROJ + C_VG + hh * 128 + ch * 8);
              *(LAS v4u*)(sh + G_V + trow * 256 + ((ch ^ ((trow & 3) << 2)) << 4)) = vv; } }
        __syncthreads();
        float cum[8], qv[8], kv[8];
        { LAS const float* lr = (LAS const float*)(sh + G_LR); float run = 0.f;
#pragma unroll
          for (int k = 0; k < 8; ++k) { const int i = 8 * w + k; float x = bg;
#pragma unroll
              for (int r = 0; r < 16; ++r) x += lr[i * 16 + r] * wg[r];
              run += log_sigmoid(x) * (1.0f / 16.0f); cum[k] = run;
              qv[k] = 0.125f * bf2f(PROJ[(tb + i) * NPROJ + C_QG + hh * 64 + c]); kv[k] = bf2f(PROJ[(tb + i) * NPROJ + C_KG + hh * 64 + c]); }
          ((LAS float*)(sh + G_SEG))[w * 64 + c] = run; }
        __syncthreads();
        { LAS const float* seg = (LAS const float*)(sh + G_SEG); float pre = 0.f, tot = 0.f;
#pragma unroll
          for (int g_ = 0; g_ < 8; ++g_) { const float sv = seg[g_ * 64 + c]; tot += sv; if (g_ < w) pre += sv; }
          const float eB = __expf(Bprev);
          unsigned kdw[4];
#pragma unroll
          for (int k = 0; k < 8; ++k) { const int i = 8 * w + k; const float bb = pre + cum[k];
              const float qe = qv[k] * __expf(bb), ke = kv[k] * __expf(-bb), kd = kv[k] * __expf(tot - bb);
              *(LAS unsigned short*)(sh + G_QE + sw128(i, c >> 3) + (c & 7) * 2) = (unsigned short)f2bf(qe);
              *(LAS unsigned short*)(sh + G_KE + sw128(i, c >> 3) + (c & 7) * 2) = (unsigned short)f2bf(ke);
              ((bf16*)(A.ws + WS_QB))[(tb + i) * 256 + hh * 64 + c] = (bf16)f2bf(qe * eB);
              if (k & 1) kdw[k >> 1] |= f2bf(kd) << 16; else kdw[k >> 1] = f2bf(kd); }
          *(LAS v4u*)(sh + G_KDT + sw128(c, w)) = (v4u){kdw[0], kdw[1], kdw[2], kdw[3]};
          if (w == 0) ((LAS float*)(sh + G_DEC))[c] = __expf(tot);
          Bprev += tot; }
        __syncthreads();
        LAS const unsigned char* qeb = sh + G_QE; LAS const unsigned char* keb = sh + G_KE; LAS const unsigned char* vbase = sh + G_V;
        bf16x8 qfr[4];
#pragma unroll
        for (int ks = 0; ks < 4; ++ks) qfr[ks] = *(LAS const bf16x8*)(qeb + sw128(32 * it + r32, 2 * ks + h));
        f32x16 oT = {};
#pragma unroll
        for (int jt = 0; jt < 2; ++jt) {
            if (jt <= it) {
                f32x16 s = {};
#pragma unroll
                for (int ks = 0; ks < 4; ++ks) { const bf16x8 kf = *(LAS const bf16x8*)(keb + sw128(32 * jt + r32, 2 * ks + h)); s = __builtin_amdgcn_mfma_f32_32x32x16_bf16(kf, qfr[ks], s, 0, 0, 0); }
                if (jt == it) {
#pragma unroll
                    for (int r = 0; r < 16; ++r) { const int j = (r & 3) + 8 * (r >> 2) + 4 * h; if (j > r32) s[r] = 0.f; }
                }
#pragma unroll
                for (int s2 = 0; s2 < 2; ++s2) {
                    v4u pw; pw.x = cvtpk(s[8 * s2], s[8 * s2 + 1]); pw.y = cvtpk(s[8 * s2 + 2], s[8 * s2 + 3]); pw.z = cvtpk(s[8 * s2 + 4], s[8 * s2 + 5]); pw.w = cvtpk(s[8 * s2 + 6], s[8 * s2 + 7]);
                    const int row = 32 * jt + 16 * s2 + 4 * h + tq;
                    const s16x4 lo = vtr(vbase + row * 256 + vcol), hi = vtr(vbase + (row + 8) * 256 + vcol);
                    const bf16x8 vf = {lo[0], lo[1], lo[2], lo[3], hi[0], hi[1], hi[2], hi[3]};
                    oT = __builtin_amdgcn_mfma_f32_32x32x16_bf16(vf, __builtin_bit_cast(bf16x8, pw), oT, 0, 0, 0);
                }
            }
        }
        if (n > 0) {
            LAS const unsigned char* stb = sh + G_ST + (n & 1) * 16384;
#pragma unroll
            for (int ks = 0; ks < 4; ++ks) { const bf16x8 sf = *(LAS const bf16x8*)(stb + sw128(32 * dvt + r32, 2 * ks + h)); oT = __builtin_amdgcn_mfma_f32_32x32x16_bf16(sf, qfr[ks], oT, 0, 0, 0); }
        }
        { float* op = (float*)(A.ws + WS_OLOC) + (tb + 32 * it + r32) * 512 + hh * 128 + 32 * dvt + 4 * h;
#pragma unroll
          for (int rq = 0; rq < 4; ++rq) *(f32x4*)(op + 8 * rq) = (f32x4){oT[4 * rq], oT[4 * rq + 1], oT[4 * rq + 2], oT[4 * rq + 3]}; }
        { const float dec = ((LAS const float*)(sh + G_DEC))[32 * it + r32];
#pragma unroll
          for (int r = 0; r < 16; ++r) accS[r] *= dec;
#pragma unroll
          for (int ks = 0; ks < 4; ++ks) {
              const bf16x8 kdf = *(LAS const bf16x8*)(sh + G_KDT + sw128(32 * it + r32, 2 * ks + h));
              const int row = 16 * ks + 8 * h + tq;
              const s16x4 lo = vtr(vbase + row * 256 + vcol), hi = vtr(vbase + (row + 4) * 256 + vcol);
              const bf16x8 vf = {lo[0], lo[1], lo[2], lo[3], hi[0], hi[1], hi[2], hi[3]};
              accS = __builtin_amdgcn_mfma_f32_32x32x16_bf16(vf, kdf, accS, 0, 0, 0);
          }
          LAS unsigned char* stn = sh + G_ST + ((n + 1) & 1) * 16384; const int d = 32 * it + r32;
#pragma unroll
          for (int r = 0; r < 16; ++r) { const int dv = 32 * dvt + (r & 3) + 8 * (r >> 2) + 4 * h; *(LAS unsigned short*)(stn + sw128(dv, d >> 3) + (d & 7) * 2) = (unsigned short)f2bf(accS[r]); } }
        __syncthreads();
    }
    { float* up = (float*)(A.ws + WS_USC) + (size_t)unit * 8192; const int d = 32 * it + r32;
#pragma unroll
      for (int r = 0; r < 16; ++r) { const int dv = 32 * dvt + (r & 3) + 8 * (r >> 2) + 4 * h; up[dv * 64 + d] = accS[r]; }
      if (w == 0) ((float*)(A.ws + WS_DSC))[unit * 64 + c] = __expf(Bprev); }
}

__device__ __forceinline__ void gla_out(const Frame& F, const Args& A, LAS unsigned char* sh, int unit) {
    const int b = unit >> 6, hh = (unit >> 4) & 3, sc = unit & 15;
    const int lane = opaque(F.lane), w = F.wave, tid = w * 64 + lane, r32 = lane & 31, h = lane >> 5;
    const bf16* PROJ = (const bf16*)(A.ws + WS_PROJ);
    const size_t tok0 = (size_t)b * SEQ + 256 * sc;
    const int d4 = (tid & 15) * 4, dvr = tid >> 4;
    f32x4 S[4];
#pragma unroll
    for (int k = 0; k < 4; ++k) S[k] = (f32x4){0.f, 0.f, 0.f, 0.f};
    const float* U0 = (const float*)(A.ws + WS_USC) + (size_t)(unit - sc) * 8192; const float* D0 = (const float*)(A.ws + WS_DSC) + (size_t)(unit - sc) * 64;
#pragma unroll 1
    for (int s = 0; s < sc; ++s) { const f32x4 dd = *(const f32x4*)(D0 + s * 64 + d4);
#pragma unroll
        for (int k = 0; k < 4; ++k) { const f32x4 u = *(const f32x4*)(U0 + (size_t)s * 8192 + (32 * k + dvr) * 64 + d4); S[k] = S[k] * dd + u; } }
    __syncthreads();
#pragma unroll
    for (int k = 0; k < 4; ++k) { const int dv = 32 * k + dvr; v2u wv; wv.x = pk2(S[k].x, S[k].y); wv.y = pk2(S[k].z, S[k].w);
        *(LAS v2u*)(sh + sw128(dv, d4 >> 3) + (d4 & 7) * 2) = wv; }
    if (sc == 15) {
        const f32x4 dd = *(const f32x4*)(D0 + 15 * 64 + d4); float* op = A.out + O_GLAP + (size_t)(b * 4 + hh) * 8192;
#pragma unroll
        for (int k = 0; k < 4; ++k) { const int dv = 32 * k + dvr; const f32x4 u = *(const f32x4*)(U0 + (size_t)15 * 8192 + dv * 64 + d4); const f32x4 e = S[k] * dd + u;
            op[(d4 + 0) * 128 + dv] = e.x; op[(d4 + 1) * 128 + dv] = e.y; op[(d4 + 2) * 128 + dv] = e.z; op[(d4 + 3) * 128 + dv] = e.w; }
    }
    __syncthreads();
    const size_t tok = tok0 + 32 * w + r32;
    f32x16 acc[4];
#pragma unroll
    for (int t = 0; t < 4; ++t) acc[t] = f32x16{};
#pragma unroll
    for (int ks = 0; ks < 4; ++ks) { const bf16x8 qb = *(const bf16x8*)((const bf16*)(A.ws + WS_QB) + tok * 256 + hh * 64 + 16 * ks + 8 * h);
#pragma unroll
        for (int t = 0; t < 4; ++t) { const bf16x8 sf = *(LAS const bf16x8*)(sh + sw128(32 * t + r32, 2 * ks + h)); acc[t] = __builtin_amdgcn_mfma_f32_32x32x16_bf16(sf, qb, acc[t], 0, 0, 0); } }
    const float* ol = (const float*)(A.ws + WS_OLOC) + tok * 512 + hh * 128;
    float ss = 0.f;
#pragma unroll
    for (int t = 0; t < 4; ++t)
#pragma unroll
        for (int rq = 0; rq < 4; ++rq) { const f32x4 v = *(const f32x4*)(ol + 32 * t + 8 * rq + 4 * h);
#pragma unroll
            for (int e = 0; e < 4; ++e) { acc[t][4 * rq + e] += v[e]; ss += acc[t][4 * rq + e] * acc[t][4 * rq + e]; } }
    ss += __shfl_xor(ss, 32);
    const float rstd = 1.0f / sqrtf(ss * (1.0f / 128.0f) + EPS);
    const float* gn = A.in[15]; const bf16* gg = PROJ + tok * NPROJ + C_GG + hh * 128;
    bf16* dst = (bf16*)(A.ws + WS_MIX) + tok * 1024 + 512 + hh * 128;
#pragma unroll
    for (int t = 0; t < 4; ++t)
#pragma unroll
        for (int rq = 0; rq < 4; ++rq) { const int dv0 = 32 * t + 8 * rq + 4 * h; const f32x4 gnv = *(const f32x4*)(gn + dv0); const v2u gw = *(const v2u*)(gg + dv0);
            const float gv[4] = {bflo(gw.x), bfhi(gw.x), bflo(gw.y), bfhi(gw.y)}; float y[4];
#pragma unroll
            for (int e = 0; e < 4; ++e) y[e] = acc[t][4 * rq + e] * rstd * gnv[e] * gv[e] / (1.0f + __expf(-gv[e]));
            v2u ov; ov.x = cvtpk(y[0], y[1]); ov.y = cvtpk(y[2], y[3]); *(v2u*)(dst + dv0) = ov; }
}

__device__ __forceinline__ void gla_sample(const Frame& F, const Args& A, LAS unsigned char* sh, int unit) {
    const int b = unit >> 2, hh = unit & 3, tid = F.wave * 64 + opaque(F.lane);
    const bf16* PROJ = (const bf16*)(A.ws + WS_PROJ);
    LAS float* la = (LAS float*)sh;
    LAS float* qs = la + 256;
    LAS float* ks = qs + 256;
    LAS float* op = ks + 256;
    LAS float* of = op + 2048;
    __syncthreads();
    if (tid < 256) { const int t = tid >> 6, c = tid & 63; const size_t tok = (size_t)TP + b * 4 + t; float x = A.in[14][hh * 64 + c];
#pragma unroll
        for (int r = 0; r < 16; ++r) x += bf2f(PROJ[tok * NPROJ + C_LR + r]) * A.in[13][r * 256 + hh * 64 + c];
        la[tid] = __expf(log_sigmoid(x) * (1.0f / 16.0f)); qs[tid] = 0.125f * bf2f(PROJ[tok * NPROJ + C_QG + hh * 64 + c]); ks[tid] = bf2f(PROJ[tok * NPROJ + C_KG + hh * 64 + c]); }
    __syncthreads();
    const int dv = tid & 127, cg = tid >> 7;
    const float* s0 = A.in[4] + (size_t)(b * 4 + hh) * 8192;
    float S[16];
#pragma unroll
    for (int k = 0; k < 16; ++k) S[k] = s0[(16 * cg + k) * 128 + dv];
#pragma unroll
    for (int t = 0; t < 4; ++t) { const float vv = bf2f(PROJ[((size_t)TP + b * 4 + t) * NPROJ + C_VG + hh * 128 + dv]); float o = 0.f;
#pragma unroll
        for (int k = 0; k < 16; ++k) { const int c = 16 * cg + k; S[k] = la[t * 64 + c] * S[k] + ks[t * 64 + c] * vv; o += qs[t * 64 + c] * S[k]; }
        op[(cg * 4 + t) * 128 + dv] = o; }
    float* so = A.out + O_GLAS + (size_t)(b * 4 + hh) * 8192;
#pragma unroll
    for (int k = 0; k < 16; ++k) so[(16 * cg + k) * 128 + dv] = S[k];
    __syncthreads();
    { const int t = tid >> 7; of[t * 128 + dv] = (op[(0 * 4 + t) * 128 + dv] + op[(1 * 4 + t) * 128 + dv]) + (op[(2 * 4 + t) * 128 + dv] + op[(3 * 4 + t) * 128 + dv]); }
    __syncthreads();
    { const int t = tid >> 7; float ss = 0.f;
      for (int k = 0; k < 128; ++k) { const float v = of[t * 128 + k]; ss += v * v; }
      const float rstd = 1.0f / sqrtf(ss * (1.0f / 128.0f) + EPS); const size_t tok = (size_t)TP + b * 4 + t;
      const float gv = bf2f(PROJ[tok * NPROJ + C_GG + hh * 128 + dv]);
      const float y = of[t * 128 + dv] * rstd * A.in[15][dv] * gv / (1.0f + __expf(-gv));
      ((bf16*)(A.ws + WS_MIX))[tok * 1024 + 512 + hh * 128 + dv] = (bf16)f2bf(y); }
}

#ifdef PROBE_PHASE
#define PREP(k) ((PROBE_PHASE) == (k) ? 2 : 1)
#else
#define PREP(k) 1
#endif
__device__ __forceinline__ void phase2(const Frame& F, const Args& A) {
    LAS unsigned char* sh = F.lds;
#ifndef SKIP_CMP
    _Pragma("unroll 1") for (int rep = 0; rep < PREP(21); ++rep) cmp_phase(F, A, sh);
#endif
    #ifndef SKIP_GLAL
    _Pragma("unroll 1") for (int rep = 0; rep < PREP(22); ++rep) for (int u = F.vcu; u < 256; u += F.G) gla_local(F, A, sh, u);
#endif
    #ifndef SKIP_GLAS
    _Pragma("unroll 1") for (int rep = 0; rep < PREP(24); ++rep) for (int u = F.vcu; u < 128; u += F.G) gla_sample(F, A, sh, u);
#endif
    __syncthreads();
    attn_fill_lut((LAS float*)(sh + AT_LUT), A.in[24], F.tid);
    __syncthreads();
    _Pragma("unroll 1") for (int rep = 0; rep < PREP(23); ++rep) for (int p = F.vcu; p < 256; p += F.G) { const int bg = p >> 5, s = p & 31;
#ifndef SKIP_WIN
 win_unit(F, A, sh, bg >> 1, bg & 1, 63 - s); win_unit(F, A, sh, bg >> 1, bg & 1, s);
#endif
 }
}
__device__ __forceinline__ void phase3(const Frame& F, const Args& A) {
    LAS unsigned char* sh = F.lds;
    #ifndef SKIP_GLAO
    _Pragma("unroll 1") for (int rep = 0; rep < PREP(31); ++rep) for (int u = F.vcu; u < 256; u += F.G) gla_out(F, A, sh, u);
#endif
    __syncthreads();
    attn_fill_lut((LAS float*)(sh + AT_LUT), A.in[24], F.tid);
    __syncthreads();
    #ifndef SKIP_SAMP
    _Pragma("unroll 1") for (int rep = 0; rep < PREP(32); ++rep) for (int u = F.vcu; u < 64; u += F.G) samp_unit(F, A, sh, u >> 1, u & 1);
#endif
    _Pragma("unroll 1") for (int rep = 0; rep < PREP(33); ++rep) for (int p = F.vcu; p < 256; p += F.G) { const int bg = p >> 5, s = p & 31;
#ifndef SKIP_NSA
 nsa_unit(F, A, sh, bg >> 1, bg & 1, 63 - s); nsa_unit(F, A, sh, bg >> 1, bg & 1, s);
#endif
 }
}

template <class Epi>
__device__ __forceinline__ void skinny_phase(const Frame& F, const bf16* Act, int lda, const bf16* Bt, int K, int ncolgrp, const Epi& E) {
    const int lane = hw_lane(), w = F.wave, c16 = lane & 15, kg = lane >> 4;
    const int tg = w & 1, kq = w >> 1, kq_len = K / 4;
    LAS f32x4* xs = (LAS f32x4*)F.lds;
    for (int job = blockIdx.x; job < 4 * ncolgrp; job += F.G) {
        const int cg = job >> 2, tok = TP + 32 * (job & 3) + 16 * tg + c16;
        const bf16* ap = Bt + (size_t)(16 * cg + c16) * K + kq * kq_len + 8 * kg;
        const bf16* bp = Act + (size_t)tok * lda + kq * kq_len + 8 * kg;
        f32x4 acc = {0.f, 0.f, 0.f, 0.f};
#pragma unroll 8
        for (int ks = 0; ks < kq_len / 32; ++ks) { const bf16x8 af = *(const bf16x8*)(ap + 32 * ks), bf = *(const bf16x8*)(bp + 32 * ks); acc = __builtin_amdgcn_mfma_f32_16x16x32_bf16(af, bf, acc, 0, 0, 0); }
        __syncthreads();
        xs[w * 64 + lane] = acc;
        __syncthreads();
        if (kq == 0) { const f32x4 v = (xs[tg * 64 + lane] + xs[(2 + tg) * 64 + lane]) + (xs[(4 + tg) * 64 + lane] + xs[(6 + tg) * 64 + lane]); E(v, tok, 16 * cg + 4 * kg, kg); }
    }
}
struct SkInProj { bf16* proj; float* out;
    __device__ __forceinline__ void operator()(f32x4 v, int tok, int col, int kg) const {
        if (col < 512) v = v * 0.125f;
        v2u w; w.x = cvtpk(v[0], v[1]); w.y = cvtpk(v[2], v[3]); *(v2u*)(proj + (size_t)tok * NPROJ + col) = w;
        if (col >= C_KV && col < C_WIN) *(f32x4*)(out + O_KV + (size_t)tok * 512 + (col - C_KV)) = v;
        else if (col >= C_WIN && col < C_GT) { const int rs = tok - TP, b = rs >> 2, i = rs & 3; *(f32x4*)(out + O_WINS + ((size_t)(b * 512 + 508 + i) * 256 + (col - C_WIN))) = v; }
    } };
struct SkResid { const float* base; float* hout; bf16* hb; float* rowss;
    __device__ __forceinline__ void operator()(f32x4 v, int tok, int col, int kg) const {
        v = v + *(const f32x4*)(base + (size_t)(tok - TP) * 1024 + col);
        *(f32x4*)(hout + (size_t)tok * 1024 + col) = v;
        v2u w; w.x = cvtpk(v[0], v[1]); w.y = cvtpk(v[2], v[3]); *(v2u*)(hb + (size_t)tok * 1024 + col) = w;
        float ss = (v[0] * v[0] + v[1] * v[1]) + (v[2] * v[2] + v[3] * v[3]); ss += __shfl_xor(ss, 16); ss += __shfl_xor(ss, 32);
        if (kg == 0) atomicAdd(rowss + tok, ss);
    } };
struct SkBf { bf16* O; int ldc;
    __device__ __forceinline__ void operator()(f32x4 v, int tok, int col, int kg) const { v2u w; w.x = cvtpk(v[0], v[1]); w.y = cvtpk(v[2], v[3]); *(v2u*)(O + (size_t)tok * ldc + col) = w; } };
struct SkPleGate { const float* h2; const bf16* ple; const float* rowss2; float* y; float* rowss3;
    __device__ __forceinline__ void operator()(f32x4 a, int tok, int col, int kg) const {
        const float rstd = __builtin_amdgcn_rsqf(rowss2[tok] * (1.0f / 1024.0f) + EPS);
        const v2u pw = *(const v2u*)(ple + (size_t)tok * 1024 + col); const f32x4 b = *(const f32x4*)(h2 + (size_t)tok * 1024 + col);
        const float pv[4] = {bflo(pw.x), bfhi(pw.x), bflo(pw.y), bfhi(pw.y)}; f32x4 v;
#pragma unroll
        for (int e = 0; e < 4; ++e) v[e] = b[e] + pv[e] * __builtin_amdgcn_rcpf(1.0f + __expf(-a[e] * rstd));
        *(f32x4*)(y + (size_t)tok * 1024 + col) = v;
        float ss = (v[0] * v[0] + v[1] * v[1]) + (v[2] * v[2] + v[3] * v[3]); ss += __shfl_xor(ss, 16); ss += __shfl_xor(ss, 32);
        if (kg == 0) atomicAdd(rowss3 + tok, ss);
    } };

typedef const __attribute__((address_space(4))) Args* ArgsP;
__device__ __forceinline__ Args load_args() {
    Args r{};
#if defined(__HIP_DEVICE_COMPILE__)
    ArgsP p = (ArgsP)__builtin_amdgcn_kernarg_segment_ptr(); asm volatile("" : "+s"(p));
#pragma unroll
    for (int i = 0; i < 26; ++i) r.in[i] = p->in[i];
    r.out = p->out; r.ws = p->ws; r.ph_lo = p->ph_lo; r.ph_hi = p->ph_hi;
#endif
    return r;
}
__global__ void __launch_bounds__(NWAVES * 64, 2) mega_fwd(Args args_unused) {
    extern __shared__ __attribute__((aligned(16))) unsigned char lds_raw[];
    Frame F;
    F.lds = (LAS unsigned char*)lds_raw;
    F.wave = __builtin_amdgcn_readfirstlane((int)threadIdx.x >> 6); F.lane = hw_lane(); F.tid = F.wave * 64 + F.lane;
    F.G = gridDim.x; { const int bx = blockIdx.x; F.vcu = (F.G % 8 == 0) ? (bx % 8) * (F.G / 8) + bx / 8 : bx; }
    int lo, hi; unsigned char* ws;
    { const Args a0 = load_args(); lo = a0.ph_lo; hi = a0.ph_hi; ws = a0.ws; }
    gu32* ctl = (gu32*)(ws + WS_CTL);
    volatile LAS unsigned* MISC = (volatile LAS unsigned*)(F.lds + MISC_OFF);
    for (int u = F.tid; u < (LDS_BYTES - RING_BYTES) / 4; u += NWAVES * 64) ((LAS unsigned*)(F.lds + RING_BYTES))[u] = 0u;
    __syncthreads();
    const bool multi = (hi - lo) > 1;
    XcdBarrier bar; bar.bar = (unsigned*)(ctl + CW_BAR); bar.x = 0; bar.st = nullptr;
    if (multi) bar = xcd_barrier_post((unsigned*)(ctl + CW_BAR), MISC + 8, F.tid);
#define IN(k) (lo <= (k) && (k) < hi)
#ifdef PROBE_PHASE
#define NREP(k) ((PROBE_PHASE) == (k) ? 2 : 1)
#else
#define NREP(k) 1
#endif
    float* dummy_rowss = (float*)(ws + WS_END);
#define SEAM(k) do { if (IN(k) && IN((k) + 1)) { F.lane = hw_lane(); F.tid = F.wave * 64 + F.lane; xcd_barrier(bar, F.tid); } } while (0)
#define REFRESH() do { F.lane = hw_lane(); F.tid = F.wave * 64 + F.lane; } while (0)

    if (IN(0)) { REFRESH(); const Args args = load_args(); _Pragma("unroll 1") for (int rep = 0; rep < NREP(0); ++rep) { __syncthreads(); p0_prologue(F, args); } } SEAM(0);
    if (IN(1)) { REFRESH(); const Args args = load_args(); unsigned char* ws = args.ws;
        pg8::Gemm g{(const pg8::bf16_t*)(ws + WS_XN), (const pg8::bf16_t*)(ws + WS_WIN), TP, NPROJ, 1024}; pg8::StaticOrder S; S.init(TP, NPROJ, F.G, (int)blockIdx.x);
        pg8::EpiInProj E{(pg8::bf16_t*)(ws + WS_PROJ), args.out};
        _Pragma("unroll 1") for (int rep = 0; rep < NREP(1); ++rep) pg8::gemm_phase<pg8::EpiInProj, pg8::StaticOrder, true, true>(F.lds, g, S, E, F.tid);
        skinny_phase(F, (const bf16*)(ws + WS_XN), 1024, (const bf16*)(ws + WS_WIN), 1024, (NIN + 15) / 16, SkInProj{(bf16*)(ws + WS_PROJ), args.out});
    } SEAM(1);
    if (IN(2)) { REFRESH(); const Args args = load_args(); phase2(F, args); } SEAM(2);
    if (IN(3)) { REFRESH(); const Args args = load_args(); phase3(F, args); } SEAM(3);
    if (IN(4)) { REFRESH(); const Args args = load_args(); unsigned char* ws = args.ws; float* rowss1 = (float*)(ws + WS_ROWSS);
        { pg8::Gemm g{(const pg8::bf16_t*)(ws + WS_MIX), (const pg8::bf16_t*)(ws + WS_WO), TP, 1024, 1024}; pg8::StaticOrder S; S.init(TP, 1024, F.G, (int)blockIdx.x);
          _Pragma("unroll 1") for (int rep = 0; rep < NREP(4); ++rep) { pg8::EpiResid E{args.in[0], args.in[1], (float*)(ws + WS_H1), (pg8::bf16_t*)(ws + WS_H1B), rep ? dummy_rowss : rowss1};
          pg8::gemm_phase<pg8::EpiResid, pg8::StaticOrder, true, true>(F.lds, g, S, E, F.tid); } }
        { pg8::Gemm g{(const pg8::bf16_t*)(ws + WS_PPLE), (const pg8::bf16_t*)(ws + WS_WPLE), TP, 1024, 256}; pg8::StaticOrder S; S.init(TP, 1024, F.G, (int)blockIdx.x);
          pg8::EpiBf E{(pg8::bf16_t*)(ws + WS_PLEB), 1024};
          _Pragma("unroll 1") for (int rep = 0; rep < NREP(41); ++rep) pg8::gemm_phase<pg8::EpiBf, pg8::StaticOrder, true, true>(F.lds, g, S, E, F.tid); }
        skinny_phase(F, (const bf16*)(ws + WS_MIX), 1024, (const bf16*)(ws + WS_WO), 1024, 64, SkResid{args.in[1], (float*)(ws + WS_H1), (bf16*)(ws + WS_H1B), rowss1});
        skinny_phase(F, (const bf16*)(ws + WS_PPLE), 256, (const bf16*)(ws + WS_WPLE), 256, 64, SkBf{(bf16*)(ws + WS_PLEB), 1024});
    } SEAM(4);
    if (IN(5)) { REFRESH(); const Args args = load_args(); unsigned char* ws = args.ws; float* rowss1 = (float*)(ws + WS_ROWSS);
        pg8::Gemm g{(const pg8::bf16_t*)(ws + WS_H1B), (const pg8::bf16_t*)(ws + WS_WGU), MPAD, NGU, 1024}; pg8::StaticOrder S; S.init(MPAD, NGU, F.G, (int)blockIdx.x);
        pg8::EpiGateUp E{(pg8::bf16_t*)(ws + WS_ACT), rowss1};
        _Pragma("unroll 1") for (int rep = 0; rep < NREP(5); ++rep) pg8::gemm_phase<pg8::EpiGateUp, pg8::StaticOrder, true, true>(F.lds, g, S, E, F.tid);
    } SEAM(5);
    if (IN(6)) { REFRESH(); const Args args = load_args(); unsigned char* ws = args.ws; float* rowss2 = (float*)(ws + WS_ROWSS) + MPAD;
        pg8::Gemm g{(const pg8::bf16_t*)(ws + WS_ACT), (const pg8::bf16_t*)(ws + WS_WDN), TP, 1024, DFF}; pg8::StaticOrder S; S.init(TP, 1024, F.G, (int)blockIdx.x);
        _Pragma("unroll 1") for (int rep = 0; rep < NREP(6); ++rep) { pg8::EpiResid E{(const float*)(ws + WS_H1), (const float*)(ws + WS_H1) + (size_t)TP * 1024, (float*)(ws + WS_H2), (pg8::bf16_t*)(ws + WS_H2B), rep ? dummy_rowss : rowss2};
        pg8::gemm_phase<pg8::EpiResid, pg8::StaticOrder, true, true>(F.lds, g, S, E, F.tid); }
        skinny_phase(F, (const bf16*)(ws + WS_ACT), DFF, (const bf16*)(ws + WS_WDN), DFF, 64, SkResid{(const float*)(ws + WS_H1) + (size_t)TP * 1024, (float*)(ws + WS_H2), (bf16*)(ws + WS_H2B), rowss2});
    } SEAM(6);
    if (IN(7)) { REFRESH(); const Args args = load_args(); unsigned char* ws = args.ws; float* rowss2 = (float*)(ws + WS_ROWSS) + MPAD; float* rowss3 = rowss2 + MPAD;
        pg8::Gemm g{(const pg8::bf16_t*)(ws + WS_H2B), (const pg8::bf16_t*)(ws + WS_WPG), TP, 1024, 1024}; pg8::StaticOrder S; S.init(TP, 1024, F.G, (int)blockIdx.x);
        _Pragma("unroll 1") for (int rep = 0; rep < NREP(7); ++rep) { pg8::EpiPleGate E{(const float*)(ws + WS_H2), (const pg8::bf16_t*)(ws + WS_PLEB), rowss2, args.out + O_Y, rep ? dummy_rowss : rowss3};
        pg8::gemm_phase<pg8::EpiPleGate, pg8::StaticOrder, true, true>(F.lds, g, S, E, F.tid); }
        skinny_phase(F, (const bf16*)(ws + WS_H2B), 1024, (const bf16*)(ws + WS_WPG), 1024, 64, SkPleGate{(const float*)(ws + WS_H2), (const bf16*)(ws + WS_PLEB), rowss2, args.out + O_Y, rowss3});
    } SEAM(7);
    if (IN(8)) { REFRESH(); const Args args = load_args(); unsigned char* ws = args.ws; float* rowss3 = (float*)(ws + WS_ROWSS) + 2 * MPAD;
        const int gw = F.vcu * NWAVES + F.wave, NGW = F.G * NWAVES; const GAS f32x4* gr = (const GAS f32x4*)args.in[25] + F.lane;
        for (int m = gw; m < MTOT; m += NGW) { GAS f32x4* yr = (GAS f32x4*)(args.out + O_Y + (size_t)m * 1024) + F.lane; const float rstd = 1.0f / sqrtf(rowss3[m] * (1.0f / 1024.0f) + EPS);
#pragma unroll
            for (int j = 0; j < 4; ++j) { const f32x4 v = yr[64 * j], gg = gr[64 * j]; yr[64 * j] = (f32x4){v.x * rstd * gg.x, v.y * rstd * gg.y, v.z * rstd * gg.z, v.w * rstd * gg.w}; } }
    }
#undef IN
#undef SEAM
#undef REFRESH
}

extern "C" void kernel_launch(void* const* d_in, const int* in_sizes, int n_in, void* d_out, int out_size, void* d_ws, size_t ws_size, hipStream_t stream) {
    static int grid = 0;
    if (grid == 0) {
        if (n_in != 26 || (size_t)out_size != O_END || ws_size < WS_END + (1u << 20)) { fprintf(stderr, "kernel_launch: unexpected shapes: n_in %d out %d ws %zu\n", n_in, out_size, ws_size); grid = -1; return; }
        int dev = 0, cus = 0, per_cu = 0;
        if (hipGetDevice(&dev) != hipSuccess || hipDeviceGetAttribute(&cus, hipDeviceAttributeMultiprocessorCount, dev) != hipSuccess) { grid = -1; return; }
        if (hipFuncSetAttribute((const void*)mega_fwd, hipFuncAttributeMaxDynamicSharedMemorySize, LDS_BYTES) != hipSuccess) { fprintf(stderr, "kernel_launch: hipFuncSetAttribute failed\n"); grid = -1; return; }
        if (hipOccupancyMaxActiveBlocksPerMultiprocessor(&per_cu, (const void*)mega_fwd, NWAVES * 64, LDS_BYTES) != hipSuccess || per_cu < 1) { fprintf(stderr, "kernel_launch: occupancy query says %d blocks per CU\n", per_cu); grid = -1; return; }
        (void)hipGetLastError();
        grid = cus;
    }
    if (grid < 0) return;
    (void)hipMemsetAsync((char*)d_ws + WS_CTL, 0, CTL_ZERO_BYTES, stream);
    Args a{};
    for (int i = 0; i < 26; ++i) a.in[i] = (const float*)d_in[i];
    a.out = (float*)d_out; a.ws = (unsigned char*)d_ws;
#ifndef N_LAUNCH_SPLIT
    a.ph_lo = 0; a.ph_hi = 9;
    hipLaunchKernelGGL(mega_fwd, dim3(grid), dim3(NWAVES * 64), LDS_BYTES, stream, a);
#else
    for (int p = 0; p < 9; ++p) { a.ph_lo = p; a.ph_hi = p + 1; hipLaunchKernelGGL(mega_fwd, dim3(grid), dim3(NWAVES * 64), LDS_BYTES, stream, a); }
#endif
}
```

Baseline: 1.305 ms.

## Dynamic work queue for phase-3 attention, defer compressed branch, use fast reciprocals

Phase 3 now draws sample-decode and prompt NSA units from per-group atomic counters, so blocks take work dynamically instead of following a static strided assignment. This is meant to cut load imbalance between uneven units. The compressed-branch P·V in nsa_unit moves into a separate final pass over the compressed keys after the selected and window outputs are combined, dropping the oc accumulator registers at the cost of reloading and rescoring the compressed K/V. Divisions become rcp intrinsics, and opaque(F.lane) becomes hw_lane(). The queue depends on the counter region being zeroed before launch.

```diff
diff --git a/kernel.hip b/kernel.hip
--- a/kernel.hip
+++ b/kernel.hip
@@ -316,7 +316,7 @@
 constexpr int NWAVES = 8;
 constexpr size_t MiB = 1u << 20;
 constexpr size_t WS_CTL = 0, CTL_ZERO_BYTES = 1 * MiB;
-constexpr int CW_BAR = 4096;
+constexpr int CW_BAR = 4096, CW_Q3 = 16384;
 constexpr size_t WS_ROWSS = 256 * 1024;
 constexpr size_t WS_WIN = 2 * MiB;
 constexpr size_t WS_WO = 8 * MiB;
@@ -513,7 +513,7 @@
     const int large = 16 + (int)(logf((float)n / 16.0f) / 2.0794415416798357f * 16.0f);
     return large < 31 ? large : 31;
 }
-constexpr int HI_BASE = 131072 + 512, AT_LUT = HI_BASE, HI_IMPA = AT_LUT + 4096, HI_IMPB = HI_IMPA + 2176, HI_SEL = HI_IMPB + 2176, HI_SCS = HI_SEL + 128, HI_TL = HI_SCS + 512, HI_XCH = HI_TL + 512, HI_END = HI_XCH + 8192;
+constexpr int HI_BASE = 131072 + 512, AT_LUT = HI_BASE, HI_IMPA = AT_LUT + 4096, HI_IMPB = HI_IMPA + 2176, HI_SEL = HI_IMPB + 2176, HI_SCS = HI_SEL + 128, HI_TL = HI_SCS + 512, HI_XCH = HI_TL + 512, HI_Q = HI_XCH + 8192, HI_END = HI_Q + 64;
 constexpr int AT_K0 = 0, AT_V0 = 16384, AT_IMPA = 36864, AT_IMPB = AT_IMPA + 64 * 65 * 4 + 64, AT_SEL = AT_IMPB + 64 * 65 * 4 + 64, AT_MISC = AT_SEL + 1024, AT_QF = ((AT_MISC + 4096 + 1023) / 1024) * 1024, AT_END = AT_QF + 32768;
 struct AttnLane {
     int koff;
@@ -598,7 +598,7 @@
 
 __device__ __forceinline__ void win_unit(const Frame& F, const Args& A, LAS unsigned char* sh, int b, int g, int qb) {
     const bf16* PROJ = (const bf16*)(A.ws + WS_PROJ);
-    const int lane = opaque(F.lane), w = F.wave, tid = w * 64 + lane;
+    const int lane = hw_lane(), w = F.wave, tid = w * 64 + lane;
     const AttnLane L = attn_lane(lane);
     const int tq = 64 * qb + 8 * w + (L.r32 >> 2), hd = g * 4 + (L.r32 & 3);
     const size_t tokq = (size_t)b * SEQ + tq;
@@ -627,7 +627,7 @@
         if (it + 1 < nt) attn_commit(sh + AT_K0 + (buf ^ 1) * 8192, sh + AT_V0 + (buf ^ 1) * 8192, tid, kr, vr);
         __syncthreads();
     }
-    const float rl = 1.0f / xsum32(l);
+    const float rl = __builtin_amdgcn_rcpf(xsum32(l));
     bf16* dst = (bf16*)(A.ws + WS_OWIN) + tokq * 512 + hd * 64;
 #pragma unroll
     for (int dt = 0; dt < 2; ++dt)
@@ -638,7 +638,7 @@
 
 __device__ __forceinline__ void nsa_unit(const Frame& F, const Args& A, LAS unsigned char* sh, int b, int g, int qb) {
     const bf16* PROJ = (const bf16*)(A.ws + WS_PROJ);
-    const int lane = opaque(F.lane), w = F.wave, tid = w * 64 + lane;
+    const int lane = hw_lane(), w = F.wave, tid = w * 64 + lane;
     const AttnLane L = attn_lane(lane);
     const int qloc = 8 * w + (L.r32 >> 2);
     const int tq = 64 * qb + qloc, hd = g * 4 + (L.r32 & 3);
@@ -660,14 +660,13 @@
     __syncthreads();
     for (int e = tid; e < 64 * 65; e += NWAVES * 64) { impA[e] = 0.f; impB[e] = 0.f; }
     float mc = -INFINITY, lc = 0.f;
-    f32x16 oc[2]; oc[0] = f32x16{}; oc[1] = f32x16{};
 #pragma unroll 1
     for (int pass = 0; pass < 2; ++pass) {
         kr = *(const v4u*)(kcs); vr = *(const v4u*)(vcs);
         __syncthreads();
         attn_commit(sh + AT_K0, sh + AT_V0, tid, kr, vr);
         __syncthreads();
-        const float mu = (mc == -INFINITY) ? 0.f : mc, il = lc > 0.f ? 1.0f / lc : 0.f;
+        const float mu = (mc == -INFINITY) ? 0.f : mc, il = lc > 0.f ? __builtin_amdgcn_rcpf(lc) : 0.f;
 #pragma unroll 1
         for (int ct = 0; ct < nct; ++ct) {
             const int buf = ct & 1;
@@ -688,7 +687,6 @@
             } else {
 #pragma unroll
                 for (int r = 0; r < 16; ++r) { t0[r] = __builtin_amdgcn_exp2f(t0[r] - mu) * il; t1[r] = __builtin_amdgcn_exp2f(t1[r] - mu) * il; }
-                attn_pv(vb, 0, L, t0, oc); attn_pv(vb, 1, L, t1, oc);
 #pragma unroll
                 for (int hf = 0; hf < 2; ++hf) {
                     float x[16];
@@ -753,17 +751,40 @@
         j = jn; buf ^= 1;
     }
     const bf16* gp = PROJ + tokq * NPROJ + C_GT + hd;
-    const float g0 = 1.0f / (1.0f + __expf(-bf2f(gp[0]))), g1 = 1.0f / (1.0f + __expf(-bf2f(gp[8]))), g2 = 1.0f / (1.0f + __expf(-bf2f(gp[16])));
-    const float rl = g1 / xsum32(l);
+    const float g0 = __builtin_amdgcn_rcpf(1.0f + __expf(-bf2f(gp[0]))), g1 = __builtin_amdgcn_rcpf(1.0f + __expf(-bf2f(gp[8]))), g2 = __builtin_amdgcn_rcpf(1.0f + __expf(-bf2f(gp[16])));
+    const float rl = g1 * __builtin_amdgcn_rcpf(xsum32(l));
     const bf16* ow = (const bf16*)(A.ws + WS_OWIN) + tokq * 512 + hd * 64;
+#pragma unroll
+    for (int dt = 0; dt < 2; ++dt)
+#pragma unroll
+        for (int rq = 0; rq < 4; ++rq) { const int d0 = 32 * dt + 8 * rq + 4 * L.h; const v2u wv = *(const v2u*)(ow + d0);
+            o[dt][4 * rq] = rl * o[dt][4 * rq] + g2 * bflo(wv.x); o[dt][4 * rq + 1] = rl * o[dt][4 * rq + 1] + g2 * bfhi(wv.x);
+            o[dt][4 * rq + 2] = rl * o[dt][4 * rq + 2] + g2 * bflo(wv.y); o[dt][4 * rq + 3] = rl * o[dt][4 * rq + 3] + g2 * bfhi(wv.y); }
+    {
+        const float mu = (mc == -INFINITY) ? 0.f : mc, il = lc > 0.f ? g0 * __builtin_amdgcn_rcpf(lc) : 0.f;
+        kr = *(const v4u*)(kcs); vr = *(const v4u*)(vcs);
+        attn_commit(sh + AT_K0, sh + AT_V0, tid, kr, vr);
+        __syncthreads();
+#pragma unroll 1
+        for (int ct = 0; ct < nct; ++ct) {
+            const int cbuf = ct & 1;
+            if (ct + 1 < nct) { kr = *(const v4u*)(kcs + (size_t)(64 * (ct + 1)) * 128); vr = *(const v4u*)(vcs + (size_t)(64 * (ct + 1)) * 128); }
+            LAS const unsigned char* kb = sh + AT_K0 + cbuf * 8192; LAS const unsigned char* vb = sh + AT_V0 + cbuf * 8192;
+            NSA_LOADQ();
+            f32x16 t0 = attn_qk(kb, 0, L, qf), t1 = attn_qk(kb, 1, L, qf);
+            score_near(t0, t1, L.h, lut, hd, tq - 31 - 1024 * ct, 16, 1 << 30, 255 - 64 * ct, true);
+#pragma unroll
+            for (int r = 0; r < 16; ++r) { t0[r] = __builtin_amdgcn_exp2f(t0[r] - mu) * il; t1[r] = __builtin_amdgcn_exp2f(t1[r] - mu) * il; }
+            attn_pv(vb, 0, L, t0, o); attn_pv(vb, 1, L, t1, o);
+            if (ct + 1 < nct) attn_commit(sh + AT_K0 + (cbuf ^ 1) * 8192, sh + AT_V0 + (cbuf ^ 1) * 8192, tid, kr, vr);
+            __syncthreads();
+        }
+    }
     bf16* dst = (bf16*)(A.ws + WS_MIX) + tokq * 1024 + hd * 64;
 #pragma unroll
     for (int dt = 0; dt < 2; ++dt)
 #pragma unroll
-        for (int rq = 0; rq < 4; ++rq) { const int d0 = 32 * dt + 8 * rq + 4 * L.h; const v2u wv = *(const v2u*)(ow + d0);
-            const float a0 = g0 * oc[dt][4 * rq] + rl * o[dt][4 * rq] + g2 * bflo(wv.x), a1 = g0 * oc[dt][4 * rq + 1] + rl * o[dt][4 * rq + 1] + g2 * bfhi(wv.x);
-            const float a2 = g0 * oc[dt][4 * rq + 2] + rl * o[dt][4 * rq + 2] + g2 * bflo(wv.y), a3 = g0 * oc[dt][4 * rq + 3] + rl * o[dt][4 * rq + 3] + g2 * bfhi(wv.y);
-            v2u ov; ov.x = cvtpk(a0, a1); ov.y = cvtpk(a2, a3); *(v2u*)(dst + d0) = ov; }
+        for (int rq = 0; rq < 4; ++rq) { v2u ov; ov.x = cvtpk(o[dt][4 * rq], o[dt][4 * rq + 1]); ov.y = cvtpk(o[dt][4 * rq + 2], o[dt][4 * rq + 3]); *(v2u*)(dst + 32 * dt + 8 * rq + 4 * L.h) = ov; }
 }
 #undef NSA_LOADQ
 
@@ -798,7 +819,7 @@
 }
 __device__ __forceinline__ void samp_unit(const Frame& F, const Args& A, LAS unsigned char* sh, int b, int g) {
     const bf16* PROJ = (const bf16*)(A.ws + WS_PROJ);
-    const int lane = opaque(F.lane), w = F.wave, tid = w * 64 + lane;
+    const int lane = hw_lane(), w = F.wave, tid = w * 64 + lane;
     const AttnLane L = attn_lane(lane);
     const bool colok = L.r32 < 16;
     const int qi = (L.r32 >> 2) & 3, hd = g * 4 + (L.r32 & 3);
@@ -837,7 +858,7 @@
         float Lc = 0.f;
 #pragma unroll
         for (int ww = 0; ww < 8; ++ww) Lc += xch[(ww * 64 + lane) * 4 + 1];
-        const float il = Lc > 0.f ? 1.0f / Lc : 0.f;
+        const float il = Lc > 0.f ? __builtin_amdgcn_rcpf(Lc) : 0.f;
 #pragma unroll
         for (int r = 0; r < 16; ++r) { t0[r] *= il; t1[r] *= il; }
         attn_pv(vb, 0, L, t0, oc); attn_pv(vb, 1, L, t1, oc);
@@ -878,7 +899,7 @@
     const unsigned long long mylo = selm[2 * qi], myhi = selm[2 * qi + 1];
     const int nsel = tlist[0];
     const bf16* gp = PROJ + tokq * NPROJ + C_GT + hd;
-    const float g0 = 1.0f / (1.0f + __expf(-bf2f(gp[0]))), g1 = 1.0f / (1.0f + __expf(-bf2f(gp[8]))), g2 = 1.0f / (1.0f + __expf(-bf2f(gp[16])));
+    const float g0 = __builtin_amdgcn_rcpf(1.0f + __expf(-bf2f(gp[0]))), g1 = __builtin_amdgcn_rcpf(1.0f + __expf(-bf2f(gp[8]))), g2 = __builtin_amdgcn_rcpf(1.0f + __expf(-bf2f(gp[16])));
 #pragma unroll
     for (int r = 0; r < 16; ++r) { oc[0][r] *= g0; oc[1][r] *= g0; }
 #pragma unroll 1
@@ -906,7 +927,7 @@
         float Lt = 0.f;
 #pragma unroll
         for (int ww = 0; ww < 8; ++ww) { const float mw = xch[(ww * 64 + lane) * 4 + 2]; Lt += (mw == -INFINITY) ? 0.f : xch[(ww * 64 + lane) * 4 + 3] * __builtin_amdgcn_exp2f(mw - M); }
-        const float sc = (m == -INFINITY || !(Lt > 0.f)) ? 0.f : (br == 0 ? g1 : g2) * __builtin_amdgcn_exp2f(m - M) / Lt;
+        const float sc = (m == -INFINITY || !(Lt > 0.f)) ? 0.f : (br == 0 ? g1 : g2) * __builtin_amdgcn_exp2f(m - M) * __builtin_amdgcn_rcpf(Lt);
 #pragma unroll
         for (int r = 0; r < 16; ++r) { oc[0][r] += sc * o[0][r]; oc[1][r] += sc * o[1][r]; }
         __syncthreads();
@@ -968,7 +989,7 @@
     }
 }
 __device__ __forceinline__ void cmp_phase(const Frame& F, const Args& A, LAS unsigned char* sh) {
-    const int lane = opaque(F.lane), w = F.wave, tid = w * 64 + lane, r32 = lane & 31, h = lane >> 5;
+    const int lane = hw_lane(), w = F.wave, tid = w * 64 + lane, r32 = lane & 31, h = lane >> 5;
     const int j = w & 1, ht = (w >> 1) & 1, kh = w >> 2;
     v4u R[16];
     int u = F.vcu;
@@ -1031,7 +1052,7 @@
 
 __device__ __forceinline__ void gla_local(const Frame& F, const Args& A, LAS unsigned char* sh, int unit) {
     const int b = unit >> 6, hh = (unit >> 4) & 3, sc = unit & 15;
-    const int lane = opaque(F.lane), w = F.wave, tid = w * 64 + lane, r32 = lane & 31, h = lane >> 5;
+    const int lane = hw_lane(), w = F.wave, tid = w * 64 + lane, r32 = lane & 31, h = lane >> 5;
     const bf16* PROJ = (const bf16*)(A.ws + WS_PROJ);
     const size_t tok0 = (size_t)b * SEQ + 256 * sc;
     const int c = lane;
@@ -1137,7 +1158,7 @@
 
 __device__ __forceinline__ void gla_out(const Frame& F, const Args& A, LAS unsigned char* sh, int unit) {
     const int b = unit >> 6, hh = (unit >> 4) & 3, sc = unit & 15;
-    const int lane = opaque(F.lane), w = F.wave, tid = w * 64 + lane, r32 = lane & 31, h = lane >> 5;
+    const int lane = hw_lane(), w = F.wave, tid = w * 64 + lane, r32 = lane & 31, h = lane >> 5;
     const bf16* PROJ = (const bf16*)(A.ws + WS_PROJ);
     const size_t tok0 = (size_t)b * SEQ + 256 * sc;
     const int d4 = (tid & 15) * 4, dvr = tid >> 4;
@@ -1186,12 +1207,12 @@
         for (int rq = 0; rq < 4; ++rq) { const int dv0 = 32 * t + 8 * rq + 4 * h; const f32x4 gnv = *(const f32x4*)(gn + dv0); const v2u gw = *(const v2u*)(gg + dv0);
             const float gv[4] = {bflo(gw.x), bfhi(gw.x), bflo(gw.y), bfhi(gw.y)}; float y[4];
 #pragma unroll
-            for (int e = 0; e < 4; ++e) y[e] = acc[t][4 * rq + e] * rstd * gnv[e] * gv[e] / (1.0f + __expf(-gv[e]));
+            for (int e = 0; e < 4; ++e) y[e] = acc[t][4 * rq + e] * rstd * gnv[e] * gv[e] * __builtin_amdgcn_rcpf(1.0f + __expf(-gv[e]));
             v2u ov; ov.x = cvtpk(y[0], y[1]); ov.y = cvtpk(y[2], y[3]); *(v2u*)(dst + dv0) = ov; }
 }
 
 __device__ __forceinline__ void gla_sample(const Frame& F, const Args& A, LAS unsigned char* sh, int unit) {
-    const int b = unit >> 2, hh = unit & 3, tid = F.wave * 64 + opaque(F.lane);
+    const int b = unit >> 2, hh = unit & 3, tid = F.wave * 64 + hw_lane();
     const bf16* PROJ = (const bf16*)(A.ws + WS_PROJ);
     LAS float* la = (LAS float*)sh;
     LAS float* qs = la + 256;
@@ -1224,7 +1245,7 @@
       for (int k = 0; k < 128; ++k) { const float v = of[t * 128 + k]; ss += v * v; }
       const float rstd = 1.0f / sqrtf(ss * (1.0f / 128.0f) + EPS); const size_t tok = (size_t)TP + b * 4 + t;
       const float gv = bf2f(PROJ[tok * NPROJ + C_GG + hh * 128 + dv]);
-      const float y = of[t * 128 + dv] * rstd * A.in[15][dv] * gv / (1.0f + __expf(-gv));
+      const float y = of[t * 128 + dv] * rstd * A.in[15][dv] * gv * __builtin_amdgcn_rcpf(1.0f + __expf(-gv));
       ((bf16*)(A.ws + WS_MIX))[tok * 1024 + 512 + hh * 128 + dv] = (bf16)f2bf(y); }
 }
 
@@ -1261,14 +1282,25 @@
     __syncthreads();
     attn_fill_lut((LAS float*)(sh + AT_LUT), A.in[24], F.tid);
     __syncthreads();
-    #ifndef SKIP_SAMP
-    _Pragma("unroll 1") for (int rep = 0; rep < PREP(32); ++rep) for (int u = F.vcu; u < 64; u += F.G) samp_unit(F, A, sh, u >> 1, u & 1);
+    { gu32* qh = (gu32*)(A.ws + WS_CTL) + CW_Q3 + 64 * (F.vcu >> 5); LAS int* slot = (LAS int*)(sh + HI_Q);
+      const int bg = (F.vcu >> 5) & 7;
+      for (;;) {
+          __syncthreads();
+          if (F.wave == 0 && hw_lane() == 0) *slot = (int)__hip_atomic_fetch_add(qh, 1u, __ATOMIC_RELAXED, __HIP_MEMORY_SCOPE_AGENT);
+          __syncthreads();
+          const int idx = *slot;
+          if (idx >= 72 * PREP(33)) break;
+          const int k = idx % 72;
+          if (k < 8) {
+#ifndef SKIP_SAMP
+              const int u = bg * 8 + k; samp_unit(F, A, sh, u >> 1, u & 1);
 #endif
-    _Pragma("unroll 1") for (int rep = 0; rep < PREP(33); ++rep) for (int p = F.vcu; p < 256; p += F.G) { const int bg = p >> 5, s = p & 31;
+          } else {
 #ifndef SKIP_NSA
- nsa_unit(F, A, sh, bg >> 1, bg & 1, 63 - s); nsa_unit(F, A, sh, bg >> 1, bg & 1, s);
+              nsa_unit(F, A, sh, bg >> 1, bg & 1, 71 - k);
 #endif
- }
+          }
+      } }
 }
 
 template <class Epi>
```

Result: faster. 1.209 ms (-7.4%).
